# Kernel tuning notes

Hardware: AMD Instinct MI355X
Metric: run time of the kernel (lower is better)

Reference implementation:

```python
"""One inference step of a conditioned hybrid decoder trunk (DEPTH layers), prompt and sample groups sharing one set of weights.

Each layer: adaLN-modulated RMSNorm -> one combined input projection whose columns are partitioned among
  A) sliding-window grouped-query softmax attention (window 128, learned per-head sinks, shared T5 relative bias),
  B) RetNet retention (xPos-style rotation, fixed multi-scale per-head decay, chunkwise recurrent form, per-head RMS norm, swish gate),
  C) Mamba-2 SSD mixer (depthwise causal conv on x/B/C, grouped B/C, chunked scan, D skip, gated grouped RMSNorm),
  and three per-channel sigmoid merge gates; branches (each D_MODEL wide) are gated, summed and sent through one output projection;
  adaLN gate + residual; then adaLN-modulated RMSNorm -> squared-ReLU MLP -> adaLN gate + residual. Final RMSNorm.

Inputs: x_prompt (BATCH, SEQ, D_MODEL), x_sample (DEC_BATCH, DEC_SEQ, D_MODEL),
  cache_win_k / cache_win_v (DEPTH, DEC_BATCH, WIN_BUF, HA_KV, HD_A) with WIN_BUF = min(WINDOW, PAST_LEN), rows in position order PAST_LEN-WIN_BUF .. PAST_LEN-1,
  state_ret (DEPTH, DEC_BATCH, HB, DK_B, DV_B), state_ssm (DEPTH, DEC_BATCH, HC, HD_C, N_C), state_conv (DEPTH, DEC_BATCH, CONV_W-1, CONV_DIM),
  c_prompt (BATCH, D_MODEL), c_sample (DEC_BATCH, D_MODEL), then weights.
Output tuple: (y_prompt (BATCH, SEQ, D_MODEL), y_sample (DEC_BATCH, DEC_SEQ, D_MODEL),
  win_k_prompt (DEPTH, BATCH, WINDOW, HA_KV, HD_A), win_v_prompt (same), ret_prompt (DEPTH, BATCH, HB, DK_B, DV_B),
  ssm_prompt (DEPTH, BATCH, HC, HD_C, N_C), conv_prompt (DEPTH, BATCH, CONV_W-1, CONV_DIM),
  win_k_sample (DEPTH, DEC_BATCH, WIN_BUF, HA_KV, HD_A), win_v_sample (same), ret_sample (DEPTH, DEC_BATCH, HB, DK_B, DV_B),
  ssm_sample (DEPTH, DEC_BATCH, HC, HD_C, N_C), conv_sample (DEPTH, DEC_BATCH, CONV_W-1, CONV_DIM)).
"""
import math
import jax, jax.numpy as jnp
from jax import lax

D_MODEL = 1024
BATCH = 16
SEQ = 2048
DEPTH = 2
DEC_BATCH = 128
DEC_SEQ = 1
PAST_LEN = 16384

WINDOW = 128
HA_Q = 16
HA_KV = 4
HD_A = D_MODEL // HA_Q
NUM_BUCKETS = 32
MAX_DISTANCE = WINDOW
HB = 8
DK_B = (D_MODEL // 2) // HB
DV_B = D_MODEL // HB
RET_CHUNK = 128
D_INNER_C = D_MODEL
HD_C = 64
HC = D_INNER_C // HD_C
N_C = 128
G_C = 2
CONV_W = 4
CONV_DIM = D_INNER_C + 2 * G_C * N_C
SSD_CHUNK = 128
D_FF = 4 * D_MODEL
EPS = 1e-6
SPLIT_SIZES = (HA_Q * HD_A, HA_KV * HD_A, HA_KV * HD_A,
               HB * DK_B, HB * DK_B, HB * DV_B, HB * DV_B,
               D_INNER_C, CONV_DIM, HC, 3 * D_MODEL)
D_IN = sum(SPLIT_SIZES)


F32 = jnp.float32


def _rmsnorm(x, w):
    xf = x.astype(F32)
    y = xf * lax.rsqrt(jnp.mean(xf * xf, axis=-1, keepdims=True) + EPS)
    return (y * w.astype(F32)).astype(x.dtype)


def _rms(x):
    xf = x.astype(F32)
    return xf * lax.rsqrt(jnp.mean(xf * xf, axis=-1, keepdims=True) + EPS)


def _split_proj(z):
    out = []
    start = 0
    for s in SPLIT_SIZES:
        out.append(z[..., start:start + s])
        start += s
    return out


def _t5_bucket(dist):
    max_exact = NUM_BUCKETS // 2
    n = jnp.maximum(dist, 0)
    nf = jnp.maximum(n, 1).astype(F32)
    large = max_exact + (jnp.log(nf / max_exact) / math.log(MAX_DISTANCE / max_exact)
                         * (NUM_BUCKETS - max_exact)).astype(jnp.int32)
    large = jnp.minimum(large, NUM_BUCKETS - 1)
    return jnp.where(n < max_exact, n, large)


def _window_attn(q, k, v, dist, valid, sinks, rel_table):
    G = HA_Q // HA_KV
    qg = q.reshape(q.shape[:-2] + (HA_KV, G, HD_A)).astype(F32)
    s = jnp.einsum('...qkgd,...skd->...kgqs', qg, k.astype(F32)) * (HD_A ** -0.5)
    bias = rel_table.astype(F32)[_t5_bucket(dist)]
    bias = jnp.moveaxis(bias, -1, -3)
    bias = bias.reshape((HA_KV, G) + bias.shape[-2:])
    s = jnp.where(valid[..., None, None, :, :], s + bias, -jnp.inf)
    sink = sinks.astype(F32).reshape(HA_KV, G, 1, 1)
    m = jnp.maximum(jnp.max(s, axis=-1, keepdims=True), sink)
    p = jnp.exp(s - m)
    p = p / (jnp.sum(p, axis=-1, keepdims=True) + jnp.exp(sink - m))
    o = jnp.einsum('...kgqs,...skd->...qkgd', p, v.astype(F32))
    return o.reshape(o.shape[:-3] + (HA_Q * HD_A,))


def _attn_prompt(q, k, v, sinks, rel_table):
    B, T = q.shape[0], q.shape[1]
    nb = T // WINDOW
    qb = q.reshape(B, nb, WINDOW, HA_Q, HD_A)
    pad = jnp.zeros((B, WINDOW, HA_KV, HD_A), k.dtype)
    kb = jnp.concatenate([pad, k], axis=1).reshape(B, nb + 1, WINDOW, HA_KV, HD_A)
    vb = jnp.concatenate([pad.astype(v.dtype), v], axis=1).reshape(B, nb + 1, WINDOW, HA_KV, HD_A)
    kk = jnp.concatenate([kb[:, :-1], kb[:, 1:]], axis=2)
    vv = jnp.concatenate([vb[:, :-1], vb[:, 1:]], axis=2)
    qi = jnp.arange(WINDOW)
    kj = jnp.arange(2 * WINDOW) - WINDOW
    dist = qi[:, None] - kj[None, :]
    kpos = jnp.arange(nb)[:, None] * WINDOW + kj[None, :]
    valid = (dist >= 0) & (dist < WINDOW) & (kpos[:, None, :] >= 0)
    o = _window_attn(qb, kk, vv, dist, valid, sinks, rel_table)
    return o.reshape(B, T, HA_Q * HD_A)


def _attn_sample(q, k_new, v_new, k_buf, v_buf, sinks, rel_table):
    Wb = k_buf.shape[1]
    T = q.shape[1]
    kk = jnp.concatenate([k_buf.astype(k_new.dtype), k_new], axis=1)
    vv = jnp.concatenate([v_buf.astype(v_new.dtype), v_new], axis=1)
    qpos = PAST_LEN + jnp.arange(T)
    kpos = PAST_LEN - Wb + jnp.arange(Wb + T)
    dist = qpos[:, None] - kpos[None, :]
    valid = (dist >= 0) & (dist < WINDOW)
    o = _window_attn(q, kk, vv, dist, valid, sinks, rel_table)
    return o, kk[:, T:], vv[:, T:]


def _xpos_rotate(x, pos):
    d = x.shape[-1]
    theta = 1.0 / (10000.0 ** jnp.linspace(0.0, 1.0, d // 2, dtype=F32))
    ang = pos.astype(F32)[:, None] * theta[None, :]
    sin = jnp.sin(ang)[:, None, :]
    cos = jnp.cos(ang)[:, None, :]
    x1, x2 = x[..., 0::2], x[..., 1::2]
    return jnp.stack([x1 * cos - x2 * sin, x1 * sin + x2 * cos], axis=-1).reshape(x.shape)


def _retention_chunk(S, q, k, v, log_gamma):
    L = q.shape[1]
    i = jnp.arange(L, dtype=F32)
    diff = i[:, None] - i[None, :]
    decay = jnp.where(diff >= 0, jnp.exp(log_gamma[:, None, None] * jnp.maximum(diff, 0.0)), 0.0)
    inner = jnp.einsum('blhd,bmhd->bhlm', q, k) * decay
    o = jnp.einsum('bhlm,bmhe->blhe', inner, v)
    q_dec = jnp.exp(log_gamma[None, :] * (i[:, None] + 1.0))
    o = o + jnp.einsum('blhd,bhde->blhe', q * q_dec[None, :, :, None], S)
    k_dec = jnp.exp(log_gamma[None, :] * (L - 1.0 - i[:, None]))
    S_new = (jnp.exp(log_gamma * L)[None, :, None, None] * S
             + jnp.einsum('blhd,blhe->bhde', k * k_dec[None, :, :, None], v))
    return S_new, o


def _ssd_chunk(h, x, dt, Bm, Cm, A):
    L = x.shape[1]
    acum = jnp.cumsum(dt * A, axis=1)
    seg = acum[:, :, None, :] - acum[:, None, :, :]
    causal = (jnp.arange(L)[:, None] >= jnp.arange(L)[None, :])[None, :, :, None]
    Lmat = jnp.where(causal, jnp.exp(jnp.where(causal, seg, 0.0)), 0.0)
    Bh = jnp.repeat(Bm, HC // G_C, axis=2)
    Ch = jnp.repeat(Cm, HC // G_C, axis=2)
    cb = jnp.einsum('bihn,bjhn->bijh', Ch, Bh)
    y = jnp.einsum('bijh,bjh,bjhp->bihp', cb * Lmat, dt, x)
    y = y + jnp.einsum('bihn,bhpn->bihp', Ch * jnp.exp(acum)[..., None], h)
    w = jnp.exp(acum[:, -1:, :] - acum) * dt
    h_new = (jnp.exp(acum[:, -1, :])[:, :, None, None] * h
             + jnp.einsum('bjh,bjhp,bjhn->bhpn', w, x, Bh))
    return h_new, y


def _scan_chunks(step, carry, xs, chunk):
    B, T = xs[0].shape[0], xs[0].shape[1]
    nc = T // chunk
    xs_c = tuple(jnp.moveaxis(a.reshape((B, nc, chunk) + a.shape[2:]), 1, 0) for a in xs)
    carry, ys = lax.scan(lambda c, xx: step(c, *xx), carry, xs_c)
    ys = jnp.moveaxis(ys, 0, 1)
    return carry, ys.reshape((B, T) + ys.shape[3:])


def _dwconv(xpad, w, b):
    T = xpad.shape[1] - (CONV_W - 1)
    out = b
    for i in range(CONV_W):
        out = out + xpad[:, i:i + T] * w[i]
    return out


def _layer(x, c, p, rel_table, state, is_prompt):
    (sinks, n1, n2, aw, ab, w_in, cw, cbias, dtb, alog, dsk, snw, w_out, w_up, w_down) = p
    B_, T = x.shape[0], x.shape[1]
    xdt = x.dtype
    mod = jnp.dot(jax.nn.silu(c), aw) + ab
    sh1, sc1, g1, sh2, sc2, g2 = jnp.split(mod[:, None, :], 6, axis=-1)
    h = _rmsnorm(x, n1) * (1 + sc1) + sh1
    aq, ak, av, bq, bk, bv, bg, cz, cxbc, cdt, gts = _split_proj(jnp.dot(h, w_in))

    aq = aq.reshape(B_, T, HA_Q, HD_A)
    ak = ak.reshape(B_, T, HA_KV, HD_A)
    av = av.reshape(B_, T, HA_KV, HD_A)
    if is_prompt:
        oa = _attn_prompt(aq, ak, av, sinks, rel_table)
        kbuf, vbuf = ak[:, T - WINDOW:], av[:, T - WINDOW:]
    else:
        oa, kbuf, vbuf = _attn_sample(aq, ak, av, state[0], state[1], sinks, rel_table)

    pos = (0 if is_prompt else PAST_LEN) + jnp.arange(T)
    log_gamma = jnp.log(1.0 - 2.0 ** (-5.0 - jnp.arange(HB, dtype=F32)))
    qb = _xpos_rotate(bq.reshape(B_, T, HB, DK_B).astype(F32), pos)
    kb = _xpos_rotate(bk.reshape(B_, T, HB, DK_B).astype(F32) * (DK_B ** -0.5), pos)
    vb = bv.reshape(B_, T, HB, DV_B).astype(F32)
    ret_step = lambda S, q, k, v: _retention_chunk(S, q, k, v, log_gamma)
    if is_prompt:
        S_ret, ob = _scan_chunks(ret_step, jnp.zeros((B_, HB, DK_B, DV_B), F32), (qb, kb, vb), RET_CHUNK)
    else:
        S_ret, ob = ret_step(state[2].astype(F32), qb, kb, vb)
    ob = jax.nn.silu(bg.astype(F32)) * _rms(ob).reshape(B_, T, HB * DV_B)

    if is_prompt:
        hist = jnp.zeros((B_, CONV_W - 1, CONV_DIM), cxbc.dtype)
    else:
        hist = state[4].astype(cxbc.dtype)
    xpad = jnp.concatenate([hist, cxbc], axis=1)
    conv_new = xpad[:, T:]
    xbc = jax.nn.silu(_dwconv(xpad, cw, cbias).astype(F32))
    xc = xbc[..., :D_INNER_C].reshape(B_, T, HC, HD_C)
    Bc = xbc[..., D_INNER_C:D_INNER_C + G_C * N_C].reshape(B_, T, G_C, N_C)
    Cc = xbc[..., D_INNER_C + G_C * N_C:].reshape(B_, T, G_C, N_C)
    dtc = jax.nn.softplus(cdt.astype(F32) + dtb.astype(F32))
    A = -jnp.exp(alog.astype(F32))
    ssd_step = lambda hs, xx, dd, bb, cc: _ssd_chunk(hs, xx, dd, bb, cc, A)
    if is_prompt:
        h_ssm, yc = _scan_chunks(ssd_step, jnp.zeros((B_, HC, HD_C, N_C), F32), (xc, dtc, Bc, Cc), SSD_CHUNK)
    else:
        h_ssm, yc = ssd_step(state[3].astype(F32), xc, dtc, Bc, Cc)
    yc = yc + dsk.astype(F32)[:, None] * xc
    yc = yc.reshape(B_, T, D_INNER_C) * jax.nn.silu(cz.astype(F32))
    oc = _rms(yc.reshape(B_, T, G_C, D_INNER_C // G_C)).reshape(B_, T, D_INNER_C) * snw.astype(F32)

    ga, gb, gc = jnp.split(jax.nn.sigmoid(gts.astype(F32)), 3, axis=-1)
    mix = (ga * oa + gb * ob + gc * oc).astype(xdt)
    x = x + g1 * jnp.dot(mix, w_out)

    h2 = _rmsnorm(x, n2) * (1 + sc2) + sh2
    x = x + g2 * jnp.dot(jnp.square(jax.nn.relu(jnp.dot(h2, w_up))), w_down)

    if is_prompt:
        dts = (xdt, xdt, xdt, xdt, xdt)
    else:
        dts = tuple(s.dtype for s in state)
    new_state = (kbuf.astype(dts[0]), vbuf.astype(dts[1]), S_ret.astype(dts[2]),
                 h_ssm.astype(dts[3]), conv_new.astype(dts[4]))
    return x, new_state


def setup_inputs(seed: int = 0) -> dict:
    key = jax.random.key(seed)
    ks = jax.random.split(key, 32)
    nrm = lambda k, shape, s: jax.random.normal(k, shape, F32) * s
    win_buf = min(WINDOW, PAST_LEN)
    dt0 = jnp.exp(jax.random.uniform(ks[20], (DEPTH, HC), F32, math.log(1e-3), math.log(1e-1)))
    return {
        "x_prompt": nrm(ks[0], (BATCH, SEQ, D_MODEL), 1.0),
        "x_sample": nrm(ks[1], (DEC_BATCH, DEC_SEQ, D_MODEL), 1.0),
        "cache_win_k": nrm(ks[2], (DEPTH, DEC_BATCH, win_buf, HA_KV, HD_A), 1.0),
        "cache_win_v": nrm(ks[3], (DEPTH, DEC_BATCH, win_buf, HA_KV, HD_A), 1.0),
        "state_ret": nrm(ks[4], (DEPTH, DEC_BATCH, HB, DK_B, DV_B), 0.1),
        "state_ssm": nrm(ks[5], (DEPTH, DEC_BATCH, HC, HD_C, N_C), 0.1),
        "state_conv": nrm(ks[6], (DEPTH, DEC_BATCH, CONV_W - 1, CONV_DIM), 1.0),
        "c_prompt": nrm(ks[7], (BATCH, D_MODEL), 1.0),
        "c_sample": nrm(ks[8], (DEC_BATCH, D_MODEL), 1.0),
        "rel_bias_table": nrm(ks[9], (NUM_BUCKETS, HA_Q), 0.5),
        "attn_sinks": nrm(ks[10], (DEPTH, HA_Q), 1.0),
        "norm1_w": 1.0 + nrm(ks[11], (DEPTH, D_MODEL), 0.01),
        "norm2_w": 1.0 + nrm(ks[12], (DEPTH, D_MODEL), 0.01),
        "ada_w": nrm(ks[13], (DEPTH, D_MODEL, 6 * D_MODEL), 0.5 * D_MODEL ** -0.5),
        "ada_b": nrm(ks[14], (DEPTH, 6 * D_MODEL), 0.02),
        "w_in": nrm(ks[15], (DEPTH, D_MODEL, D_IN), D_MODEL ** -0.5),
        "conv_w": nrm(ks[16], (DEPTH, CONV_W, CONV_DIM), CONV_W ** -0.5),
        "conv_b": nrm(ks[17], (DEPTH, CONV_DIM), 0.02),
        "dt_bias": dt0 + jnp.log(-jnp.expm1(-dt0)),
        "A_log": jnp.log(jax.random.uniform(ks[18], (DEPTH, HC), F32, 1.0, 16.0)),
        "D_skip": 1.0 + nrm(ks[19], (DEPTH, HC), 0.1),
        "ssm_norm_w": 1.0 + nrm(ks[21], (DEPTH, D_INNER_C), 0.01),
        "w_out": nrm(ks[22], (DEPTH, D_MODEL, D_MODEL), D_MODEL ** -0.5),
        "w_up": nrm(ks[23], (DEPTH, D_MODEL, D_FF), D_MODEL ** -0.5),
        "w_down": nrm(ks[24], (DEPTH, D_FF, D_MODEL), D_FF ** -0.5),
        "final_norm_w": 1.0 + nrm(ks[25], (D_MODEL,), 0.01),
    }


def reference(x_prompt, x_sample, cache_win_k, cache_win_v, state_ret, state_ssm, state_conv,
              c_prompt, c_sample, rel_bias_table, attn_sinks, norm1_w, norm2_w, ada_w, ada_b,
              w_in, conv_w, conv_b, dt_bias, A_log, D_skip, ssm_norm_w, w_out, w_up, w_down,
              final_norm_w):
    xp, xs = x_prompt, x_sample
    sp, ss = [], []
    for l in range(DEPTH):
        p = (attn_sinks[l], norm1_w[l], norm2_w[l], ada_w[l], ada_b[l], w_in[l], conv_w[l], conv_b[l],
             dt_bias[l], A_log[l], D_skip[l], ssm_norm_w[l], w_out[l], w_up[l], w_down[l])
        xp, st_p = _layer(xp, c_prompt, p, rel_bias_table, None, True)
        xs, st_s = _layer(xs, c_sample, p, rel_bias_table,
                          (cache_win_k[l], cache_win_v[l], state_ret[l], state_ssm[l], state_conv[l]), False)
        sp.append(st_p)
        ss.append(st_s)
    stk = lambda sts, i: jnp.stack([s[i] for s in sts], axis=0)
    y_prompt = _rmsnorm(xp, final_norm_w)
    y_sample = _rmsnorm(xs, final_norm_w)
    return (y_prompt, y_sample,
            stk(sp, 0), stk(sp, 1), stk(sp, 2), stk(sp, 3), stk(sp, 4),
            stk(ss, 0), stk(ss, 1), stk(ss, 2), stk(ss, 3), stk(ss, 4))
```

## Files before the change

### kernel.hip

```cpp
#include <hip/hip_runtime.h>
#include <hip/hip_bf16.h>
#include <hip/hip_cooperative_groups.h>
#include <cstdio>
namespace cg = cooperative_groups;

#ifndef FUSED
#define FUSED 1
#endif

typedef unsigned short u16;
using bf16 = __hip_bfloat16;
using bf16x8 = __attribute__((ext_vector_type(8))) short;
using s16x4  = __attribute__((ext_vector_type(4))) short;
using f32x4  = __attribute__((ext_vector_type(4))) float;
using f32x16 = __attribute__((ext_vector_type(16))) float;
using u32x4  = __attribute__((ext_vector_type(4))) unsigned;
using u32x2  = __attribute__((ext_vector_type(2))) unsigned;
#define DI __device__ __forceinline__

constexpr int D = 1024, DIN = 10256, ZS = 10496, DFF = 4096;
constexpr int MPROMPT = 32768, MVALID = 32896;
constexpr int HALF_ROWS = 16384, ZROWS = 16640;
constexpr int C_AQ = 0, C_AK = 1024, C_AV = 1280, C_BQ = 1536, C_BK = 2048, C_BV = 2560, C_BG = 3584, C_CZ = 4608,
              C_CX = 5632, C_DT = 7168, C_GA = 7184, C_GB = 8208, C_GC = 9232;
constexpr int MODS = 12288;
constexpr float EPS = 1e-6f;
constexpr int NT = 512;

constexpr size_t O_YP = 0, O_YS = O_YP + 33554432, O_WKP = O_YS + 131072, O_WVP = O_WKP + 1048576, O_RETP = O_WVP + 1048576,
                 O_SSMP = O_RETP + 2097152, O_CONVP = O_SSMP + 4194304, O_WKS = O_CONVP + 147456, O_WVS = O_WKS + 8388608,
                 O_RETS = O_WVS + 8388608, O_SSMS = O_RETS + 16777216, O_CONVS = O_SSMS + 33554432;
constexpr size_t WS_CTR = 0, WS_BT = 256, WS_SC = 16384, WS_MOD = WS_SC + 524288, WS_AWT = WS_MOD + 7077888,
                 WS_WIN = WS_AWT + 25165824, WS_WOUT = WS_WIN + 42991616, WS_WUP = WS_WOUT + 4194304, WS_WDN = WS_WUP + 16777216,
                 WS_H = WS_WDN + 16777216, WS_YC = WS_H + 34078720, WS_Z = WS_YC + 34078720, WS_XBC = WS_Z + 349306880,
                 WS_DT = WS_XBC + 51118080, WS_SS1 = WS_DT + 1064960, WS_SS2 = WS_SS1 + 66560, WS_C1 = WS_SS2 + 66560,
                 WS_C2 = WS_C1 + 6045696, WS_SHB = WS_C2 + 4718592, WS_END = WS_SHB + 1572864;
constexpr int LDS_BYTES = 147456;

struct Params {
  const float *x_prompt, *x_sample, *cache_k, *cache_v, *state_ret, *state_ssm, *state_conv, *c_prompt, *c_sample, *rel, *sinks,
      *n1, *n2, *ada_w, *ada_b, *w_in, *conv_w, *conv_b, *dt_bias, *A_log, *D_skip, *snw, *w_out, *w_up, *w_down, *fnw;
  float* out; unsigned char* ws; int ph_lo, ph_hi;
};

typedef float f32x2v __attribute__((ext_vector_type(2)));
typedef __bf16 bf16x2v __attribute__((ext_vector_type(2)));
DI unsigned pack2(float a, float b) { f32x2v v = {a, b}; return __builtin_bit_cast(unsigned, __builtin_convertvector(v, bf16x2v)); }
DI u16 f2bf(float x) { return (u16)(pack2(x, 0.f) & 0xffffu); }
DI float bf2f(u16 h) { return __uint_as_float(((unsigned)h) << 16); }
DI float bfs(short h) { return __uint_as_float(((unsigned)(u16)h) << 16); }
DI bf16x8 ld8(const u16* p) { return *reinterpret_cast<const bf16x8*>(p); }
DI void st8(u16* p, bf16x8 v) { *reinterpret_cast<bf16x8*>(p) = v; }
DI bf16x8 cat4(s16x4 lo, s16x4 hi) { return __builtin_shufflevector(lo, hi, 0, 1, 2, 3, 4, 5, 6, 7); }
DI f32x16 zero16() { f32x16 v; _Pragma("unroll") for (int i = 0; i < 16; ++i) v[i] = 0.f; return v; }
DI int crow(int i, int h) { return (i & 3) + 8 * (i >> 2) + 4 * h; }
#define MFMA32(a, b, c) __builtin_amdgcn_mfma_f32_32x32x16_bf16((a), (b), (c), 0, 0, 0)
template <int S> DI bf16x8 packP(const f32x16& x) {
  u32x4 p; p[0] = pack2(x[8 * S], x[8 * S + 1]); p[1] = pack2(x[8 * S + 2], x[8 * S + 3]);
  p[2] = pack2(x[8 * S + 4], x[8 * S + 5]); p[3] = pack2(x[8 * S + 6], x[8 * S + 7]);
  return __builtin_bit_cast(bf16x8, p);
}
DI bf16x8 pack8(const float* v) {
  u32x4 p; p[0] = pack2(v[0], v[1]); p[1] = pack2(v[2], v[3]); p[2] = pack2(v[4], v[5]); p[3] = pack2(v[6], v[7]);
  return __builtin_bit_cast(bf16x8, p);
}
DI void st4bf(u16* p, float a, float b, float c, float d) { u32x2 v; v[0] = pack2(a, b); v[1] = pack2(c, d); *reinterpret_cast<u32x2*>(p) = v; }
DI float siluf(float x) { return x / (1.f + __expf(-x)); }
DI float sigmf(float x) { return 1.f / (1.f + __expf(-x)); }
DI float softplusf(float x) { return x > 20.f ? x : log1pf(expf(x)); }
DI int otid() { int t = threadIdx.x; asm volatile("" : "+v"(t)); return t; }
template <class T> DI T* optr(T* p) { asm volatile("" : "+s"(p)); return p; }
DI int modrow(int r) { return r < MPROMPT ? (r >> 11) : 16 + (r - MPROMPT); }
DI void sincos_rev(float ang, float& s, float& c) {
  float k = rintf(ang * 0.15915494309189535f);
  float red = fmaf(-k, 6.28318548202514648f, ang);
  red = fmaf(-k, -1.7484555e-7f, red);
  float fr = red * 0.15915494309189535f;
  s = __builtin_amdgcn_sinf(fr); c = __builtin_amdgcn_cosf(fr);
}

constexpr int BM = 256, BK = 64, HALFT = 128, HT = HALFT * BK;
DI int lds_byte(int r, int c) { int st = (r >> 4) * 2 + (c >> 5), rr = r & 15, cc = c & 31, ob = rr * 64 + cc * 2; return st * 1024 + (ob ^ (((ob >> 9) & 1) << 5)); }
DI void stage_rc(int b, int& R, int& C) { int st = b / 1024, sb = b % 1024, swz = sb ^ (((sb >> 9) & 1) << 5); R = (st >> 1) * 16 + swz / 64; C = (st & 1) * 32 + (swz % 64) / 2; }

struct Epi {
  int kind;
  u16* c16; int ldc;
  int rb, nv;
  const float* res_p; const float* res_s;
  float* xout;
  const float* mod; int goff;
  float* modout; const float* ada_b;
  u16* shb;
  float* cout;
  int fuse;
  const float* fw; int fsc; u16* fa; float* fss;
  int cons;
  const float* css; const float* cc; int ccld;
};

#define LAS __attribute__((address_space(3)))
constexpr int HTB = HALFT * BK * 2;
DI void epilogue(const f32x4 (&acc)[2][2][4][2], const Epi& E, int brow, int bcol, int wr, int wc, int fr, int fq, int at) {
  const int col0 = bcol + wc * 32 + fq * 4;
  const int row0 = brow + wr * 64 + fr;
  const bool ptile = (E.rb + brow + 255) < MPROMPT;
  const int pb = (E.rb + brow) >> 11;
#define ECOL(j) (col0 + ((j) >> 1) * HALFT + ((j) & 1) * 16)
#define EROW(g) (row0 + ((g) >> 2) * HALFT + ((g) & 3) * 16)
#define EACC(g, j) acc[(g) >> 2][(j) >> 1][(g) & 3][(j) & 1]
  if (E.kind <= 1) {
    float ssv[8]; f32x4 cv[4];
    if (E.cons) {
      _Pragma("unroll") for (int g = 0; g < 8; ++g) ssv[g] = E.css[EROW(g)];
      if (ptile) { _Pragma("unroll") for (int j = 0; j < 4; ++j) cv[j] = *reinterpret_cast<const f32x4*>(E.cc + (size_t)pb * E.ccld + ECOL(j)); }
    }
    _Pragma("unroll") for (int g = 0; g < 8; ++g) {
      const int row = EROW(g);
      float rsv = 1.f;
      if (E.cons) {
        rsv = rsqrtf(ssv[g] * (1.f / D) + EPS);
        if (!ptile) { const int mrc = min(modrow(E.rb + row), 143);
          _Pragma("unroll") for (int j = 0; j < 4; ++j) cv[j] = *reinterpret_cast<const f32x4*>(E.cc + (size_t)mrc * E.ccld + ECOL(j)); }
      }
      _Pragma("unroll") for (int j = 0; j < 4; ++j) {
        f32x4 v = EACC(g, j);
        if (E.cons) v = v * rsv + cv[j];
        if (E.kind == 1) { _Pragma("unroll") for (int q = 0; q < 4; ++q) { const float a = fmaxf(v[q], 0.f); v[q] = a * a; } }
        st4bf(E.c16 + (size_t)row * E.ldc + ECOL(j), v[0], v[1], v[2], v[3]);
      }
    }
  } else if (E.kind == 2) {
    if (at) {
      _Pragma("unroll") for (int g = 0; g < 8; ++g) {
        const int row = EROW(g);
        if (row < E.nv) {
          const int r = E.rb + row;
          _Pragma("unroll") for (int j = 0; j < 4; ++j) {
            const f32x4 gg = *reinterpret_cast<const f32x4*>(E.mod + (size_t)modrow(r) * MODS + E.goff + ECOL(j));
            const f32x4 v = EACC(g, j);
            float* xp = E.xout + (size_t)r * D + ECOL(j);
            _Pragma("unroll") for (int q = 0; q < 4; ++q) unsafeAtomicAdd(xp + q, gg[q] * v[q]);
          }
        }
      }
    } else {
      f32x4 g4[4], w4[4], s4[4], xc[4], xq[4];
      const float* mrow0 = E.mod + (size_t)pb * MODS;
      if (ptile) { _Pragma("unroll") for (int j = 0; j < 4; ++j) { g4[j] = *reinterpret_cast<const f32x4*>(mrow0 + E.goff + ECOL(j));
          if (E.fuse) s4[j] = *reinterpret_cast<const f32x4*>(mrow0 + E.fsc + ECOL(j)); } }
      if (E.fuse) { _Pragma("unroll") for (int j = 0; j < 4; ++j) w4[j] = *reinterpret_cast<const f32x4*>(E.fw + ECOL(j)); }
#define LOADX(g, dst) do { const int _row = EROW(g); const int _r = E.rb + _row; \
        const float* _rs = (_r < MPROMPT) ? (E.res_p + (size_t)_r * D) : (E.res_s + (size_t)(_r - MPROMPT) * D); \
        _Pragma("unroll") for (int j = 0; j < 4; ++j) dst[j] = (_row < E.nv) ? *reinterpret_cast<const f32x4*>(_rs + ECOL(j)) : (f32x4){0.f, 0.f, 0.f, 0.f}; } while (0)
      LOADX(0, xc);
      _Pragma("unroll") for (int g = 0; g < 8; ++g) {
        const int row = EROW(g); const int r = E.rb + row; const bool ok = row < E.nv;
        if (g + 1 < 8) LOADX(g + 1, xq);
        if (!ptile && ok) { const float* mr = E.mod + (size_t)modrow(r) * MODS;
          _Pragma("unroll") for (int j = 0; j < 4; ++j) { g4[j] = *reinterpret_cast<const f32x4*>(mr + E.goff + ECOL(j)); if (E.fuse) s4[j] = *reinterpret_cast<const f32x4*>(mr + E.fsc + ECOL(j)); } }
        float ssq = 0.f;
        if (ok) {
          _Pragma("unroll") for (int j = 0; j < 4; ++j) {
            const f32x4 xn = xc[j] + g4[j] * EACC(g, j);
            *reinterpret_cast<f32x4*>(E.xout + (size_t)r * D + ECOL(j)) = xn;
            if (E.fuse) {
              const f32x4 a = xn * w4[j] * (s4[j] + 1.f);
              st4bf(E.fa + (size_t)row * D + ECOL(j), a[0], a[1], a[2], a[3]);
              ssq += xn[0] * xn[0] + xn[1] * xn[1] + xn[2] * xn[2] + xn[3] * xn[3];
            }
          }
        }
        if (E.fuse) {
          ssq += __shfl_xor(ssq, 16); ssq += __shfl_xor(ssq, 32);
          if (fq == 0 && ok) unsafeAtomicAdd(E.fss + row, ssq);
        }
        _Pragma("unroll") for (int j = 0; j < 4; ++j) xc[j] = xq[j];
      }
#undef LOADX
    }
  } else if (E.kind == 3) {
    _Pragma("unroll") for (int g = 0; g < 8; ++g) {
      const int row = EROW(g);
      if (row < 144) {
        _Pragma("unroll") for (int j = 0; j < 4; ++j) {
          const int col = ECOL(j);
          const f32x4 bb = *reinterpret_cast<const f32x4*>(E.ada_b + col);
          const f32x4 o = EACC(g, j) + bb;
          *reinterpret_cast<f32x4*>(E.modout + (size_t)row * MODS + col) = o;
          const int ch = col >> 10;
          const int sl = (ch == 6) ? 0 : (ch == 3) ? 1 : (ch == 9) ? 2 : -1;
          if (sl >= 0) st4bf(E.shb + ((size_t)sl * 256 + row) * D + (col & 1023), o[0], o[1], o[2], o[3]);
        }
      }
    }
  } else {
    _Pragma("unroll") for (int g = 0; g < 8; ++g) {
      const int row = EROW(g);
      if (row < 144) { _Pragma("unroll") for (int j = 0; j < 4; ++j) *reinterpret_cast<f32x4*>(E.cout + (size_t)row * E.ldc + ECOL(j)) = EACC(g, j); }
    }
  }
#undef ECOL
#undef EROW
#undef EACC
}

DI void tile_of(int tile, int ntm, int ntn, int& pm, int& pn) {
  const int nig = 8 * ntn, gid = tile / nig, fm = gid * 8, gsz = min(ntm - fm, 8);
  pm = fm + ((tile % nig) % gsz); pn = (tile % nig) / gsz;
}

DI void gemm_phase(char* shm_, const bf16* __restrict__ Ag, const bf16* __restrict__ Btg, int K, int ntm, int ntn, const Epi& E, int split, int toff) {
  LAS unsigned char* lds = (LAS unsigned char*)shm_;
  const int tid = otid(), wid = __builtin_amdgcn_readfirstlane(tid >> 6), lane = tid & 63, wr = wid >> 2, wc = wid & 3, fr = lane & 15, fq = lane >> 4;
  const int ntk = K / BK;
  const int ntmf = split ? ntm - 1 : ntm, nfull = ntmf * ntn;
  const int G = gridDim.x, ntiles = nfull + (split ? ntn * (K / 256) : 0);
  const int bxr = (G % 8 == 0) ? (int)((blockIdx.x % 8) * (G / 8) + blockIdx.x / 8) : (int)blockIdx.x;
  unsigned voffA[2];
  _Pragma("unroll") for (int i = 0; i < 2; ++i) { int R, C; stage_rc(tid * 16 + i * 8192, R, C); voffA[i] = (unsigned)(R * K + C) * 2u; }
  const size_t kstep = (size_t)(BK * 2), hstep = (size_t)HALFT * K * 2, tstep = 2 * hstep;
  const unsigned ldsw = (unsigned)wid * 1024u;
  const int aoff = lds_byte(wr * 64 + fr, fq * 8), boff = lds_byte(wc * 32 + fr, fq * 8);
#define PSA(b, h) (((b) * 2 + (h)) * HTB)
#define PSB(b, h) ((4 + (b) * 2 + (h)) * HTB)
#define PSTAGE(bufoff, gbase) do { _Pragma("unroll") for (int _i = 0; _i < 2; ++_i) \
    __builtin_amdgcn_global_load_lds((const unsigned*)((const char*)(gbase) + voffA[_i]), (LAS unsigned*)(lds + (bufoff) + ldsw + _i * 8192), 16, 0, 0); } while (0)
#define PLDA(dst, b, h) do { _Pragma("unroll") for (int m = 0; m < 4; ++m) _Pragma("unroll") for (int k = 0; k < 2; ++k) dst[m][k] = *(const LAS bf16x8*)(lds + PSA(b, h) + aoff + m * 2048 + k * 1024); } while (0)
#define PLDB(dst, b, h) do { _Pragma("unroll") for (int n = 0; n < 2; ++n) _Pragma("unroll") for (int k = 0; k < 2; ++k) dst[n][k] = *(const LAS bf16x8*)(lds + PSB(b, h) + boff + n * 2048 + k * 1024); } while (0)
#define PMMA(ai, bj, At, Bq) do { __builtin_amdgcn_s_setprio(1); _Pragma("unroll") for (int m = 0; m < 4; ++m) _Pragma("unroll") for (int n = 0; n < 2; ++n) _Pragma("unroll") for (int k = 0; k < 2; ++k) \
    acc[ai][bj][m][n] = __builtin_amdgcn_mfma_f32_16x16x32_bf16(Bq[n][k], At[m][k], acc[ai][bj][m][n], 0, 0, 0); __builtin_amdgcn_s_setprio(0); } while (0)
#define WAIT_V(n) asm volatile("s_waitcnt vmcnt(" #n ")" ::: "memory")
#define WAIT_L(n) asm volatile("s_waitcnt lgkmcnt(" #n ")" ::: "memory")
#define BAR __builtin_amdgcn_s_barrier()
#define SCHED __builtin_amdgcn_sched_barrier(0)
  int tile = bxr - toff;
  if (tile < 0 || tile >= ntiles) return;
#define UNIT_OF(u, PM, PN, K0, NTU, AT) do { if ((u) < nfull) { tile_of((u), ntmf, ntn, PM, PN); K0 = 0; NTU = ntk; AT = 0; } \
    else { const int _s = (u) - nfull; PN = _s % ntn; PM = ntmf; K0 = (_s / ntn) * 256; NTU = 4; AT = 1; } } while (0)
  int pm, pn, k0, nt, at; UNIT_OF(tile, pm, pn, k0, nt, at);
  f32x4 acc[2][2][4][2];
  _Pragma("unroll") for (int a = 0; a < 2; ++a) _Pragma("unroll") for (int b = 0; b < 2; ++b) _Pragma("unroll") for (int m = 0; m < 4; ++m) _Pragma("unroll") for (int n = 0; n < 2; ++n) acc[a][b][m][n] = (f32x4){0.f, 0.f, 0.f, 0.f};
  bf16x8 At[4][2], B0[2][2], B1[2][2];
  const char* cA = (const char*)Ag + (size_t)pm * tstep + (size_t)k0 * 2; const char* cB = (const char*)Btg + (size_t)pn * tstep + (size_t)k0 * 2;
  PSTAGE(PSB(0, 0), cB); PSTAGE(PSA(0, 0), cA); PSTAGE(PSB(0, 1), cB + hstep); PSTAGE(PSA(0, 1), cA + hstep);
  if (wr == 1) BAR;
  WAIT_V(4); BAR;
  PSTAGE(PSB(1, 0), cB + kstep); PSTAGE(PSA(1, 0), cA + kstep); PSTAGE(PSB(1, 1), cB + hstep + kstep);
  WAIT_V(6); BAR;
  for (;;) {
    const int ntile = tile + G;
    const bool has_next = ntile < ntiles;
    int npm = pm, npn = pn, nk0 = k0, nnt = nt, nat = at; if (has_next) UNIT_OF(ntile, npm, npn, nk0, nnt, nat);
    const char* nA = has_next ? (const char*)Ag + (size_t)npm * tstep + (size_t)nk0 * 2 : cA; const char* nB = has_next ? (const char*)Btg + (size_t)npn * tstep + (size_t)nk0 * 2 : cB;
    for (int t = 0; t < nt; t += 2) {
      const bool last = (t == nt - 2);
      const char* a1 = cA + (size_t)(t + 1) * kstep;
      const char* a2 = last ? nA : cA + (size_t)(t + 2) * kstep; const char* b2 = last ? nB : cB + (size_t)(t + 2) * kstep;
      const char* a3 = a2 + kstep; const char* b3 = b2 + kstep;
      PLDB(B0, 0, 0); SCHED; PLDA(At, 0, 0); PSTAGE(PSA(1, 1), a1 + hstep);
      WAIT_L(8); BAR; WAIT_L(0); PMMA(0, 0, At, B0); BAR; SCHED;
      PLDB(B1, 0, 1); PSTAGE(PSB(0, 0), b2);
      BAR; WAIT_L(0); PMMA(0, 1, At, B1); BAR;
      PLDA(At, 0, 1); PSTAGE(PSA(0, 0), a2);
      BAR; WAIT_L(0); PMMA(1, 0, At, B0); BAR; SCHED;
      PSTAGE(PSB(0, 1), b2 + hstep);
      WAIT_V(6); BAR; PMMA(1, 1, At, B1); BAR;
      PLDB(B0, 1, 0); SCHED; PLDA(At, 1, 0); PSTAGE(PSA(0, 1), a2 + hstep);
      WAIT_L(8); BAR; WAIT_L(0); PMMA(0, 0, At, B0); BAR; SCHED;
      PLDB(B1, 1, 1); PSTAGE(PSB(1, 0), b3);
      BAR; WAIT_L(0); PMMA(0, 1, At, B1); BAR;
      PLDA(At, 1, 1); PSTAGE(PSA(1, 0), a3);
      BAR; WAIT_L(0); PMMA(1, 0, At, B0); BAR; SCHED;
      PSTAGE(PSB(1, 1), b3 + hstep);
      WAIT_V(6); BAR; PMMA(1, 1, At, B1); BAR;
    }
    epilogue(acc, E, pm * BM, pn * BM, wr, wc, fr, fq, at);
    if (!has_next) break;
    _Pragma("unroll") for (int a = 0; a < 2; ++a) _Pragma("unroll") for (int b = 0; b < 2; ++b) _Pragma("unroll") for (int m = 0; m < 4; ++m) _Pragma("unroll") for (int n = 0; n < 2; ++n) acc[a][b][m][n] = (f32x4){0.f, 0.f, 0.f, 0.f};
    tile = ntile; pm = npm; pn = npn; k0 = nk0; nt = nnt; at = nat; cA = nA; cB = nB;
  }
  WAIT_V(0);
  if (wr == 0) BAR;
  BAR;
}

struct TJob { const float* src; u16* dst; int K, N, tk, tn; };
DI TJob tjob_of(const Params& P, unsigned char* ws, int job) {
  TJob J; const int l = job / 6464; int j = job % 6464;
  if (j < 2624) { J.src = P.w_in + (size_t)l * D * DIN; J.dst = (u16*)(ws + WS_WIN) + (size_t)l * ZS * D; J.K = D; J.N = DIN; J.tk = j / 164; J.tn = j % 164; }
  else if ((j -= 2624) < 256) { J.src = P.w_out + (size_t)l * D * D; J.dst = (u16*)(ws + WS_WOUT) + (size_t)l * D * D; J.K = D; J.N = D; J.tk = j / 16; J.tn = j % 16; }
  else if ((j -= 256) < 1024) { J.src = P.w_up + (size_t)l * D * DFF; J.dst = (u16*)(ws + WS_WUP) + (size_t)l * DFF * D; J.K = D; J.N = DFF; J.tk = j / 64; J.tn = j % 64; }
  else if ((j -= 1024) < 1024) { J.src = P.w_down + (size_t)l * DFF * D; J.dst = (u16*)(ws + WS_WDN) + (size_t)l * D * DFF; J.K = DFF; J.N = D; J.tk = j / 16; J.tn = j % 16; }
  else { j -= 1024; J.src = P.ada_w + (size_t)l * D * 6144; J.dst = (u16*)(ws + WS_AWT) + (size_t)l * 6144 * D; J.K = D; J.N = 6144; J.tk = j / 96; J.tn = j % 96; }
  return J;
}
DI void tjob_load(const TJob& J, int tid, f32x4 (&v)[2]) {
  const int nn = (tid & 15) * 4, n = J.tn * 64 + nn;
  _Pragma("unroll") for (int i = 0; i < 2; ++i) { const int kk = (tid >> 4) + 32 * i;
    v[i] = (n < J.N) ? *reinterpret_cast<const f32x4*>(J.src + (size_t)(J.tk * 64 + kk) * J.N + n) : (f32x4){0.f, 0.f, 0.f, 0.f}; }
}

DI void prep_phase(char* shm, const Params& P) {
  float* tl = (float*)shm;
  unsigned char* ws = optr(P.ws);
  int bx_ = blockIdx.x; asm volatile("" : "+s"(bx_));
  int G_ = gridDim.x; asm volatile("" : "+s"(G_));
  const int G = G_, bx = bx_, tid = otid();
  const int njobs = 2 * 6464;
  if (bx < njobs) {
    f32x4 v[2];
    { const TJob J0 = tjob_of(P, ws, bx); tjob_load(J0, tid, v); }
    _Pragma("unroll 1") for (int job = bx; job < njobs; job += G) {
      __syncthreads();
      { const int nn = (tid & 15) * 4; _Pragma("unroll") for (int i = 0; i < 2; ++i) { const int kk = (tid >> 4) + 32 * i;
          _Pragma("unroll") for (int q = 0; q < 4; ++q) tl[kk * 65 + nn + q] = v[i][q]; } }
      if (job + G < njobs) { const TJob Jn = tjob_of(P, ws, job + G); tjob_load(Jn, tid, v); }
      __syncthreads();
      { const TJob Jc = tjob_of(P, ws, job);
        const int nn = tid >> 3, kp = tid & 7; float o[8]; _Pragma("unroll") for (int j = 0; j < 8; ++j) o[j] = tl[(kp * 8 + j) * 65 + nn];
        st8(Jc.dst + (size_t)(Jc.tn * 64 + nn) * Jc.K + Jc.tk * 64 + kp * 8, pack8(o)); }
    }
  }
  { unsigned* shb = (unsigned*)(ws + WS_SHB); _Pragma("unroll 1") for (int e = bx * NT + tid; e < 3 * 256 * 1024 / 2; e += G * NT) shb[e] = 0u; }
  u16* sc = (u16*)(ws + WS_SC);
  _Pragma("unroll 1") for (int e = bx * NT + tid; e < 256 * 1024; e += G * NT) {
    int row = e >> 10, c = e & 1023; float v = 0.f;
    if (row < 16) v = siluf(P.c_prompt[row * D + c]); else if (row < 144) v = siluf(P.c_sample[(row - 16) * D + c]);
    sc[e] = f2bf(v);
  }
  if (bx == 0) {
    float* bt = (float*)(ws + WS_BT);
    for (int e = tid; e < 128 * 16; e += NT) {
      int n = e >> 4, hd = e & 15; int bk;
      if (n < 16) bk = n; else { float nf = (float)n; int lg = 16 + (int)(logf(nf / 16.f) / 2.0794415416798357f * 16.f); bk = lg < 31 ? lg : 31; }
      bt[e] = P.rel[bk * 16 + hd];
    }
  }
}

DI void norm_phase(const Params& P, int l, int hf, int which  , bool from_input) {
  const int RB = hf * HALF_ROWS, NV = hf ? 16512 : 16384, NR = hf ? 16640 : 16384;
  const int tid = otid(); const int w = tid >> 6, lane = tid & 63;
  u16* H = (u16*)(optr(P.ws) + WS_H);
  const float* mod = (const float*)(optr(P.ws) + WS_MOD);
  const float* nw = (which ? P.n2 : P.n1) + l * D;
  const int stride = gridDim.x * 8;
  f32x4 nx[4];
#define NORM_SRC(lrow) (from_input ? ((RB + (lrow)) < MPROMPT ? P.x_prompt + (size_t)(RB + (lrow)) * D : P.x_sample + (size_t)(RB + (lrow) - MPROMPT) * D) : P.out + (size_t)(RB + (lrow)) * D)
  f32x4 nsh[4], nsc[4], nw4[4];
  _Pragma("unroll") for (int k = 0; k < 4; ++k) nw4[k] = *reinterpret_cast<const f32x4*>(nw + lane * 4 + 256 * k);
#define NORM_LOAD(lrow) do { const float* _xr = NORM_SRC(lrow); const float* _mr = mod + (size_t)modrow(RB + (lrow)) * MODS + l * 6144 + which * 3072; \
    _Pragma("unroll") for (int k = 0; k < 4; ++k) { nx[k] = *reinterpret_cast<const f32x4*>(_xr + lane * 4 + 256 * k); nsh[k] = *reinterpret_cast<const f32x4*>(_mr + lane * 4 + 256 * k); nsc[k] = *reinterpret_cast<const f32x4*>(_mr + 1024 + lane * 4 + 256 * k); } } while (0)
  int lr = blockIdx.x * 8 + w;
  if (lr < NV) NORM_LOAD(lr);
  _Pragma("unroll 1") for (; lr < NR; lr += stride) {
    u16* hrow = H + (size_t)lr * D;
    if (lr >= NV) { _Pragma("unroll") for (int k = 0; k < 4; ++k) st4bf(hrow + lane * 4 + 256 * k, 0.f, 0.f, 0.f, 0.f); continue; }
    const int r = RB + lr;
    f32x4 x[4], csh[4], csc[4]; float ss = 0.f;
    _Pragma("unroll") for (int k = 0; k < 4; ++k) { x[k] = nx[k]; csh[k] = nsh[k]; csc[k] = nsc[k]; ss += x[k][0] * x[k][0] + x[k][1] * x[k][1] + x[k][2] * x[k][2] + x[k][3] * x[k][3]; }
    if (lr + stride < NV) NORM_LOAD(lr + stride);
    for (int o = 32; o >= 1; o >>= 1) ss += __shfl_xor(ss, o);
    const float rs = rsqrtf(ss * (1.f / D) + EPS);
    if (from_input && r >= MPROMPT) { _Pragma("unroll") for (int k = 0; k < 4; ++k) *reinterpret_cast<f32x4*>(P.out + (size_t)r * D + lane * 4 + 256 * k) = x[k]; }
    _Pragma("unroll") for (int k = 0; k < 4; ++k) {
      const int c = lane * 4 + 256 * k;
      f32x4 y = x[k] * rs * nw4[k] * (csc[k] + 1.f) + csh[k];
      st4bf(hrow + c, y[0], y[1], y[2], y[3]);
    }
  }
}

DI void final_norm_phase(const Params& P) {
  const int tid = otid(); const int w = tid >> 6, lane = tid & 63;
  const int stride = gridDim.x * 8;
  f32x4 nx[4], fw4[4];
  _Pragma("unroll") for (int k = 0; k < 4; ++k) fw4[k] = *reinterpret_cast<const f32x4*>(P.fnw + lane * 4 + 256 * k);
  int r = blockIdx.x * 8 + w;
  if (r < MVALID) { _Pragma("unroll") for (int k = 0; k < 4; ++k) nx[k] = *reinterpret_cast<const f32x4*>(P.out + (size_t)r * D + lane * 4 + 256 * k); }
  _Pragma("unroll 1") for (; r < MVALID; r += stride) {
    float* xr = P.out + (size_t)r * D;
    f32x4 x[4]; float ss = 0.f;
    _Pragma("unroll") for (int k = 0; k < 4; ++k) { x[k] = nx[k]; ss += x[k][0] * x[k][0] + x[k][1] * x[k][1] + x[k][2] * x[k][2] + x[k][3] * x[k][3]; }
    if (r + stride < MVALID) { _Pragma("unroll") for (int k = 0; k < 4; ++k) nx[k] = *reinterpret_cast<const f32x4*>(P.out + (size_t)(r + stride) * D + lane * 4 + 256 * k); }
    for (int o = 32; o >= 1; o >>= 1) ss += __shfl_xor(ss, o);
    const float rs = rsqrtf(ss * (1.f / D) + EPS);
    _Pragma("unroll") for (int k = 0; k < 4; ++k) { const int c = lane * 4 + 256 * k; *reinterpret_cast<f32x4*>(xr + c) = x[k] * rs * fw4[k]; }
  }
}

DI void conv_phase(const Params& P, int l, int hf) {
  const int tid = otid();
  const u16* Z = (const u16*)(optr(P.ws) + WS_Z);
  u16* XBC = (u16*)(optr(P.ws) + WS_XBC);
  float* DT = (float*)(optr(P.ws) + WS_DT);
  const float* cw = P.conv_w + (size_t)l * 4 * 1536;
  const float* cb = P.conv_b + (size_t)l * 1536;
  const int nstrips = 16384 / 32;
  for (int sp = blockIdx.x * 2; sp < nstrips; sp += gridDim.x * 2) {
    if (tid < 384) {
      const int part = tid % 192, strip = sp + tid / 192, ch0 = part * 8;
      const int lr0 = strip * 32;
      float w[4][8], bias[8];
      _Pragma("unroll") for (int i = 0; i < 4; ++i) { const f32x4 a = *reinterpret_cast<const f32x4*>(cw + i * 1536 + ch0), b = *reinterpret_cast<const f32x4*>(cw + i * 1536 + ch0 + 4);
        _Pragma("unroll") for (int j = 0; j < 4; ++j) { w[i][j] = a[j]; w[i][4 + j] = b[j]; } }
      { const f32x4 a = *reinterpret_cast<const f32x4*>(cb + ch0), b = *reinterpret_cast<const f32x4*>(cb + ch0 + 4);
        _Pragma("unroll") for (int j = 0; j < 4; ++j) { bias[j] = a[j]; bias[4 + j] = b[j]; } }
      bf16x8 h0, h1, h2;
      const u16* zp = Z + (size_t)lr0 * ZS + C_CX + ch0;
      if ((lr0 & 2047) == 0) { _Pragma("unroll") for (int j = 0; j < 8; ++j) { h0[j] = 0; h1[j] = 0; h2[j] = 0; } }
      else { h0 = ld8(zp - 3 * (size_t)ZS); h1 = ld8(zp - 2 * (size_t)ZS); h2 = ld8(zp - (size_t)ZS); }
      u16* xo = XBC + (size_t)lr0 * 1536 + ch0;
      _Pragma("unroll 1") for (int rb = 0; rb < 32; rb += 8) {
        bf16x8 cur[8];
        _Pragma("unroll") for (int k = 0; k < 8; ++k) cur[k] = ld8(zp + (size_t)(rb + k) * ZS);
        _Pragma("unroll") for (int k = 0; k < 8; ++k) {
          float a[8];
          _Pragma("unroll") for (int j = 0; j < 8; ++j) a[j] = siluf(bias[j] + w[0][j] * bfs(h0[j]) + w[1][j] * bfs(h1[j]) + w[2][j] * bfs(h2[j]) + w[3][j] * bfs(cur[k][j]));
          st8(xo + (size_t)(rb + k) * 1536, pack8(a));
          h0 = h1; h1 = h2; h2 = cur[k];
        }
      }
    } else {
      const int t = tid - 384;
      u16 zv[8];
      _Pragma("unroll") for (int k = 0; k < 8; ++k) { const int u = t + 128 * k; zv[k] = Z[(size_t)(sp * 32 + (u >> 4)) * ZS + C_DT + (u & 15)]; }
      const float dtb = P.dt_bias[l * 16 + (t & 15)];
      _Pragma("unroll") for (int k = 0; k < 8; ++k) { const int u = t + 128 * k; DT[(size_t)(sp * 32 + (u >> 4)) * 16 + (u & 15)] = softplusf(bf2f(zv[k]) + dtb); }
    }
  }
}

DI void mix_phase(const Params& P, int l, int hf) {
  const int NV = hf ? 16512 : 16384, NR = hf ? 16640 : 16384;
  const int tid = otid(); const int w = tid >> 6, lane = tid & 63;
  u16* H = (u16*)(optr(P.ws) + WS_H);
  const u16* Z = (const u16*)(optr(P.ws) + WS_Z);
  const u16* YC = (const u16*)(optr(P.ws) + WS_YC);
  const float* snw = P.snw + l * D;
  bf16x8 nob[2], ny[2], ncz[2], noa[2], nbg[2], nga[2], ngb[2], ngc[2];
#define MIX_LOAD(row) do { const u16* zr = Z + (size_t)(row) * ZS + lane * 8; const u16* yr = YC + (size_t)(row) * D + lane * 8; \
    _Pragma("unroll") for (int k = 0; k < 2; ++k) { \
      nob[k] = ld8(zr + C_BV + 512 * k); ny[k] = ld8(yr + 512 * k); ncz[k] = ld8(zr + C_CZ + 512 * k); noa[k] = ld8(zr + C_AQ + 512 * k); \
      nbg[k] = ld8(zr + C_BG + 512 * k); nga[k] = ld8(zr + C_GA + 512 * k); ngb[k] = ld8(zr + C_GB + 512 * k); ngc[k] = ld8(zr + C_GC + 512 * k); } } while (0)
  const int stride = gridDim.x * 8;
  f32x4 snv[2][2];
  _Pragma("unroll") for (int k = 0; k < 2; ++k) { snv[k][0] = *reinterpret_cast<const f32x4*>(snw + lane * 8 + 512 * k); snv[k][1] = *reinterpret_cast<const f32x4*>(snw + lane * 8 + 512 * k + 4); }
  int lr = blockIdx.x * 8 + w;
  if (lr < NV) MIX_LOAD(lr);
  float* SS1 = (float*)(optr(P.ws) + WS_SS1); float* SS2 = (float*)(optr(P.ws) + WS_SS2);
  _Pragma("unroll 1") for (; lr < NR; lr += stride) {
    u16* hrow = H + (size_t)lr * D + lane * 8;
    if (lane == 0) { SS1[lr] = 0.f; SS2[lr] = 0.f; }
    if (lr >= NV) { _Pragma("unroll") for (int k = 0; k < 2; ++k) { st4bf(hrow + 512 * k, 0.f, 0.f, 0.f, 0.f); st4bf(hrow + 512 * k + 4, 0.f, 0.f, 0.f, 0.f); } continue; }
    bf16x8 vob[2], vy[2], vcz[2], voa[2], vbg[2], vga[2], vgb[2], vgc[2];
    _Pragma("unroll") for (int k = 0; k < 2; ++k) { vob[k] = nob[k]; vy[k] = ny[k]; vcz[k] = ncz[k]; voa[k] = noa[k]; vbg[k] = nbg[k]; vga[k] = nga[k]; vgb[k] = ngb[k]; vgc[k] = ngc[k]; }
    if (lr + stride < NV) MIX_LOAD(lr + stride);
    _Pragma("unroll") for (int k = 0; k < 2; ++k) {
      float ob[8], yg[8], so = 0.f, sy = 0.f;
      _Pragma("unroll") for (int j = 0; j < 8; ++j) { float o = bfs(vob[k][j]); ob[j] = o; so += o * o; float t = bfs(vy[k][j]) * siluf(bfs(vcz[k][j])); yg[j] = t; sy += t * t; }
      so += __shfl_xor(so, 1); so += __shfl_xor(so, 2); so += __shfl_xor(so, 4); so += __shfl_xor(so, 8);
      for (int o = 32; o >= 1; o >>= 1) sy += __shfl_xor(sy, o);
      const float ro = rsqrtf(so * (1.f / 128.f) + EPS), ry = rsqrtf(sy * (1.f / 512.f) + EPS);
      float m[8];
      const f32x4 s0 = snv[k][0], s1 = snv[k][1];
      _Pragma("unroll") for (int j = 0; j < 8; ++j) {
        const float obn = ob[j] * ro * siluf(bfs(vbg[k][j]));
        const float ocn = yg[j] * ry * (j < 4 ? s0[j & 3] : s1[j & 3]);
        m[j] = sigmf(bfs(vga[k][j])) * bfs(voa[k][j]) + sigmf(bfs(vgb[k][j])) * obn + sigmf(bfs(vgc[k][j])) * ocn;
      }
      st8(hrow + 512 * k, pack8(m));
    }
  }
}

DI void att_prompt_item(char* shm, const Params& P, int l, int hf, int b, int blk, int kvh) {
  u16* Ks = (u16*)shm;
  u16* Vt = Ks + 256 * 72;
  float* bias = (float*)(Vt + 64 * 268);
  u16* Z = (u16*)(optr(P.ws) + WS_Z);
  const float* bt = (const float*)(optr(P.ws) + WS_BT);
  const int tid = otid(), lane = tid & 63, w = tid >> 6;
  const int lr0 = b * 2048 + blk * 128 - hf * HALF_ROWS;
  const int g = w >> 1, qh = kvh * 4 + g, r = lane & 31, h = lane >> 5;
  bf16x8 qall[2][4];
  _Pragma("unroll") for (int qq = 0; qq < 2; ++qq) { const u16* qp = Z + (size_t)(lr0 + ((w & 1) * 2 + qq) * 32 + r) * ZS + C_AQ + qh * 64;
    _Pragma("unroll") for (int s = 0; s < 4; ++s) qall[qq][s] = ld8(qp + 16 * s + 8 * h); }
  const float sink = P.sinks[l * 16 + qh];
  const float btv = bt[(tid & 127) * 16 + kvh * 4 + (tid >> 7)];
  __syncthreads();
  {
    bf16x8 kr[4], vr[4];
    _Pragma("unroll") for (int it = 0; it < 4; ++it) { const int c = tid + it * NT, key = c >> 3, part = c & 7;
      if (blk > 0 || key >= 128) { const u16* src = Z + (size_t)(lr0 - 128 + key) * ZS; kr[it] = ld8(src + C_AK + kvh * 64 + part * 8); vr[it] = ld8(src + C_AV + kvh * 64 + part * 8); }
      else { _Pragma("unroll") for (int j = 0; j < 8; ++j) { kr[it][j] = 0; vr[it][j] = 0; } } }
    _Pragma("unroll") for (int it = 0; it < 4; ++it) { const int c = tid + it * NT, key = c >> 3, part = c & 7;
      st8(Ks + key * 72 + part * 8, kr[it]);
      _Pragma("unroll") for (int jj = 0; jj < 8; ++jj) Vt[(part * 8 + jj) * 268 + key] = (u16)vr[it][jj]; }
  }
  { const int g3 = tid >> 7, dist = tid & 127; bias[g3 * 192 + 32 + dist] = btv * 1.4426950408889634f;
    if (tid < 256) { const int g2 = tid >> 6, k = tid & 63; bias[g2 * 192 + (k < 32 ? k : 128 + k)] = 0.f; } }
  __syncthreads();
  _Pragma("unroll") for (int qq = 0; qq < 2; ++qq) {
    const int qt = (w & 1) * 2 + qq, qi = qt * 32 + r;
    u16* qrow = Z + (size_t)(lr0 + qi) * ZS + C_AQ + qh * 64;
    bf16x8 qf[4];
    _Pragma("unroll") for (int s = 0; s < 4; ++s) qf[s] = qall[qq][s];
    f32x16 O0 = zero16(), O1 = zero16();
    float m = sink * 1.4426950408889634f, lsum = 1.f;
    const int kt0 = (blk == 0) ? 4 : qt;
    _Pragma("unroll 1") for (int kt = kt0; kt <= qt + 4; ++kt) {
      f32x16 S = zero16();
      _Pragma("unroll") for (int s = 0; s < 4; ++s) { const bf16x8 kf = ld8(Ks + (kt * 32 + r) * 72 + 16 * s + 8 * h); S = MFMA32(kf, qf[s], S); }
      const float* bp = bias + g * 192 + 32 + (qi - 32 * kt + 128 - 4 * h);
      float mloc = -INFINITY;
      _Pragma("unroll") for (int i = 0; i < 16; ++i) S[i] = fmaf(S[i], 0.125f * 1.4426950408889634f, bp[-((i & 3) + 8 * (i >> 2))]);
      if (kt == qt) { _Pragma("unroll") for (int i = 0; i < 16; ++i) S[i] = (crow(i, h) > r) ? S[i] : -INFINITY; }
      if (kt == qt + 4) { _Pragma("unroll") for (int i = 0; i < 16; ++i) S[i] = (crow(i, h) <= r) ? S[i] : -INFINITY; }
      _Pragma("unroll") for (int i = 0; i < 16; ++i) mloc = fmaxf(mloc, S[i]);
      mloc = fmaxf(mloc, __shfl_xor(mloc, 32));
      const float mnew = fmaxf(m, mloc), alpha = __builtin_amdgcn_exp2f(m - mnew);
      float ps = 0.f;
      _Pragma("unroll") for (int i = 0; i < 16; ++i) { const float p = __builtin_amdgcn_exp2f(S[i] - mnew); S[i] = p; ps += p; }
      ps += __shfl_xor(ps, 32);
      lsum = lsum * alpha + ps; m = mnew;
      _Pragma("unroll") for (int i = 0; i < 16; ++i) { O0[i] *= alpha; O1[i] *= alpha; }
      const bf16x8 p0 = packP<0>(S), p1 = packP<1>(S);
      { const u16* vp = Vt + (r) * 268 + kt * 32 + 4 * h;
        O0 = MFMA32(cat4(*(const s16x4*)vp, *(const s16x4*)(vp + 8)), p0, O0);
        O0 = MFMA32(cat4(*(const s16x4*)(vp + 16), *(const s16x4*)(vp + 24)), p1, O0); }
      { const u16* vp = Vt + (32 + r) * 268 + kt * 32 + 4 * h;
        O1 = MFMA32(cat4(*(const s16x4*)vp, *(const s16x4*)(vp + 8)), p0, O1);
        O1 = MFMA32(cat4(*(const s16x4*)(vp + 16), *(const s16x4*)(vp + 24)), p1, O1); }
    }
    const float inv = 1.f / lsum;
    _Pragma("unroll") for (int gq = 0; gq < 4; ++gq) {
      st4bf(qrow + 8 * gq + 4 * h, O0[4 * gq] * inv, O0[4 * gq + 1] * inv, O0[4 * gq + 2] * inv, O0[4 * gq + 3] * inv);
      st4bf(qrow + 32 + 8 * gq + 4 * h, O1[4 * gq] * inv, O1[4 * gq + 1] * inv, O1[4 * gq + 2] * inv, O1[4 * gq + 3] * inv);
    }
  }
  if (blk == 15) {
    float* wk = P.out + O_WKP + (size_t)(l * 16 + b) * 128 * 256 + kvh * 64;
    float* wv = P.out + O_WVP + (size_t)(l * 16 + b) * 128 * 256 + kvh * 64;
    for (int idx = tid; idx < 128 * 64; idx += NT) { const int j = idx >> 6, d = idx & 63; wk[j * 256 + d] = bf2f(Ks[(128 + j) * 72 + d]); wv[j * 256 + d] = bf2f(Vt[d * 268 + 128 + j]); }
  }
}

DI void ret_prompt_item(char* shm, const Params& P, int l, int hf, int b, int hd) {
  u16* QQ = (u16*)shm;
  u16* KK = QQ + 128 * 72;
  u16* KKt = KK + 128 * 72;
  u16* Vt = KKt + 64 * 136;
  u16* St = Vt + 128 * 136;
  float* th = (float*)(St + 128 * 72);
  u16* Z = (u16*)(optr(P.ws) + WS_Z);
  const int tid = otid(), lane = tid & 63, w = tid >> 6, r = lane & 31, hh = lane >> 5;
  const float log2g = log2f(1.f - exp2f(-5.f - (float)hd));
  const float g128 = exp2f(log2g * 128.f);
  __syncthreads();
  for (int e = tid; e < 128 * 72; e += NT) St[e] = 0;
  if (tid < 32) th[tid] = 1.f / powf(10000.f, (float)tid / 31.f);
  f32x16 Sacc = zero16();
  const int lt = w & 3, eh = w >> 2;
  bf16x8 qv[2], kv[2], vv[4];
#define RET_ISSUE(cc) do { const int _lr = b * 2048 + (cc) * 128 - hf * HALF_ROWS; \
    _Pragma("unroll") for (int it = 0; it < 2; ++it) { const int idx = tid + it * NT, row = idx & 127, part = idx >> 7; \
      const u16* zr = Z + (size_t)(_lr + row) * ZS; qv[it] = ld8(zr + C_BQ + hd * 64 + part * 8); kv[it] = ld8(zr + C_BK + hd * 64 + part * 8); } \
    _Pragma("unroll") for (int it = 0; it < 4; ++it) { const int idx = tid + it * NT, row = idx & 127, part = idx >> 7; \
      vv[it] = ld8(Z + (size_t)(_lr + row) * ZS + C_BV + hd * 128 + part * 8); } } while (0)
  RET_ISSUE(0);
  _Pragma("unroll 1") for (int c = 0; c < 16; ++c) {
    const int tok0 = c * 128;
    const int lrow0 = b * 2048 + tok0 - hf * HALF_ROWS;
    __syncthreads();
    {
      _Pragma("unroll") for (int it = 0; it < 2; ++it) {
        const int idx = tid + it * NT, row = idx & 127, part = idx >> 7;
        const float pos = (float)(tok0 + row);
        const float gq = exp2f(log2g * (float)(row + 1)), gk = 0.125f * exp2f(-log2g * (float)(row + 1));
        float qo[8], ko[8];
        _Pragma("unroll") for (int pr = 0; pr < 4; ++pr) {
          float sn, cs; sincos_rev(pos * th[part * 4 + pr], sn, cs);
          const float q1 = bfs(qv[it][2 * pr]), q2 = bfs(qv[it][2 * pr + 1]), k1 = bfs(kv[it][2 * pr]), k2 = bfs(kv[it][2 * pr + 1]);
          qo[2 * pr] = (q1 * cs - q2 * sn) * gq; qo[2 * pr + 1] = (q1 * sn + q2 * cs) * gq;
          ko[2 * pr] = (k1 * cs - k2 * sn) * gk; ko[2 * pr + 1] = (k1 * sn + k2 * cs) * gk;
        }
        st8(QQ + row * 72 + part * 8, pack8(qo));
        st8(KK + row * 72 + part * 8, pack8(ko));
        _Pragma("unroll") for (int jj = 0; jj < 8; ++jj) KKt[(part * 8 + jj) * 136 + row] = f2bf(ko[jj]);
      }
      _Pragma("unroll") for (int it = 0; it < 4; ++it) { const int idx = tid + it * NT, row = idx & 127, part = idx >> 7;
        _Pragma("unroll") for (int jj = 0; jj < 8; ++jj) Vt[(part * 8 + jj) * 136 + row] = (u16)vv[it][jj]; }
    }
    if (c + 1 < 16) RET_ISSUE(c + 1);
    __syncthreads();
    bf16x8 qf[4];
    _Pragma("unroll") for (int s = 0; s < 4; ++s) qf[s] = ld8(QQ + (lt * 32 + r) * 72 + 16 * s + 8 * hh);
    f32x16 O0 = zero16(), O1 = zero16();
    _Pragma("unroll") for (int s = 0; s < 4; ++s) {
      O0 = MFMA32(ld8(St + ((2 * eh) * 32 + r) * 72 + 16 * s + 8 * hh), qf[s], O0);
      O1 = MFMA32(ld8(St + ((2 * eh + 1) * 32 + r) * 72 + 16 * s + 8 * hh), qf[s], O1);
    }
    _Pragma("unroll 1") for (int mk = 0; mk <= lt; ++mk) {
      f32x16 Aa = zero16();
      _Pragma("unroll") for (int s = 0; s < 4; ++s) Aa = MFMA32(ld8(KK + (mk * 32 + r) * 72 + 16 * s + 8 * hh), qf[s], Aa);
      if (mk == lt) _Pragma("unroll") for (int i = 0; i < 16; ++i) if (crow(i, hh) > r) Aa[i] = 0.f;
      const bf16x8 p0 = packP<0>(Aa), p1 = packP<1>(Aa);
      { const u16* vp = Vt + ((2 * eh) * 32 + r) * 136 + mk * 32 + 4 * hh;
        O0 = MFMA32(cat4(*(const s16x4*)vp, *(const s16x4*)(vp + 8)), p0, O0);
        O0 = MFMA32(cat4(*(const s16x4*)(vp + 16), *(const s16x4*)(vp + 24)), p1, O0); }
      { const u16* vp = Vt + ((2 * eh + 1) * 32 + r) * 136 + mk * 32 + 4 * hh;
        O1 = MFMA32(cat4(*(const s16x4*)vp, *(const s16x4*)(vp + 8)), p0, O1);
        O1 = MFMA32(cat4(*(const s16x4*)(vp + 16), *(const s16x4*)(vp + 24)), p1, O1); }
    }
    { u16* orow = Z + (size_t)(lrow0 + lt * 32 + r) * ZS + C_BV + hd * 128 + (2 * eh) * 32;
      _Pragma("unroll") for (int gq = 0; gq < 4; ++gq) {
        st4bf(orow + 8 * gq + 4 * hh, O0[4 * gq], O0[4 * gq + 1], O0[4 * gq + 2], O0[4 * gq + 3]);
        st4bf(orow + 32 + 8 * gq + 4 * hh, O1[4 * gq], O1[4 * gq + 1], O1[4 * gq + 2], O1[4 * gq + 3]);
      } }
    _Pragma("unroll") for (int s = 0; s < 8; ++s)
      Sacc = MFMA32(ld8(Vt + (lt * 32 + r) * 136 + 16 * s + 8 * hh), ld8(KKt + (eh * 32 + r) * 136 + 16 * s + 8 * hh), Sacc);
    _Pragma("unroll") for (int i = 0; i < 16; ++i) Sacc[i] *= g128;
    __syncthreads();
    _Pragma("unroll") for (int i = 0; i < 16; ++i) St[(lt * 32 + crow(i, hh)) * 72 + eh * 32 + r] = f2bf(Sacc[i]);
  }
  float* so = P.out + O_RETP + (size_t)((l * 16 + b) * 8 + hd) * 8192 + (size_t)(eh * 32 + r) * 128 + lt * 32;
  _Pragma("unroll") for (int gq = 0; gq < 4; ++gq) *reinterpret_cast<f32x4*>(so + 8 * gq + 4 * hh) = (f32x4){Sacc[4 * gq], Sacc[4 * gq + 1], Sacc[4 * gq + 2], Sacc[4 * gq + 3]};
}

DI void ssd_prompt_item(char* shm, const Params& P, int l, int hf, int b, int hc) {
  u16* Bm = (u16*)shm;
  u16* Cm = Bm + 128 * 136;
  u16* Xs = Cm + 128 * 136;
  u16* XwT = Xs + 64 * 136;
  u16* Hs = XwT + 64 * 136;
  float* acum = (float*)(Hs + 64 * 136);
  float* dtv = acum + 128;
  float* tot = dtv + 128;
  const u16* Z = (const u16*)(optr(P.ws) + WS_Z);
  u16* YC = (u16*)(optr(P.ws) + WS_YC);
  const u16* XBC = (const u16*)(optr(P.ws) + WS_XBC);
  const float* DT = (const float*)(optr(P.ws) + WS_DT);
  const int tid = otid(), lane = tid & 63, w = tid >> 6, r = lane & 31, hh = lane >> 5;
  const int g = hc >> 3;
  const float Aneg = -expf(P.A_log[l * 16 + hc]), dtb = P.dt_bias[l * 16 + hc], dsk = P.D_skip[l * 16 + hc];
  const float* cw = P.conv_w + (size_t)l * 4 * 1536;
  const float* cb = P.conv_b + (size_t)l * 1536;
  const int lrowb = b * 2048 - hf * HALF_ROWS;
  __syncthreads();
  for (int e = tid; e < 64 * 136; e += NT) Hs[e] = 0;
  f32x16 Hacc = zero16();
  const int pt = w >> 2, it = w & 3;
  bf16x8 pB[4], pC[4], pX[2]; float pdt = 0.f;
#define SSD_ISSUE(cc) do { const int _t0 = (cc) * 128; \
    _Pragma("unroll") for (int itr = 0; itr < 4; ++itr) { const int idx = tid + itr * NT, row = idx >> 4, part = idx & 15; \
      const u16* _p = XBC + (size_t)(lrowb + _t0 + row) * 1536 + g * 128 + part * 8; pB[itr] = ld8(_p + 1024); pC[itr] = ld8(_p + 1280); } \
    _Pragma("unroll") for (int itr = 0; itr < 2; ++itr) { const int idx = tid + itr * NT, row = idx & 127, part = idx >> 7; \
      pX[itr] = ld8(XBC + (size_t)(lrowb + _t0 + row) * 1536 + hc * 64 + part * 8); } \
    if (tid < 128) pdt = DT[(size_t)(lrowb + _t0 + tid) * 16 + hc]; } while (0)
  SSD_ISSUE(0);
  _Pragma("unroll 1") for (int c = 0; c < 16; ++c) {
    const int tok0 = c * 128;
    bf16x8 xr[2]; xr[0] = pX[0]; xr[1] = pX[1];
    if (tid < 128) {
      const float dt = pdt;
      float v = dt * Aneg;
      for (int o = 1; o < 64; o <<= 1) { const float t = __shfl_up(v, o); if (lane >= o) v += t; }
      dtv[tid] = dt; acum[tid] = v;
      if (tid == 63) tot[0] = v;
    }
    _Pragma("unroll") for (int itr = 0; itr < 4; ++itr) { const int idx = tid + itr * NT, row = idx >> 4, part = idx & 15;
      st8(Bm + row * 136 + part * 8, pB[itr]); st8(Cm + row * 136 + part * 8, pC[itr]); }
    __syncthreads();
    if (tid >= 64 && tid < 128) acum[tid] += tot[0];
    __syncthreads();
    const float alast = acum[127];
    _Pragma("unroll") for (int itr = 0; itr < 2; ++itr) {
      const int idx = tid + itr * NT, row = idx & 127, part = idx >> 7;
      const float wj = __expf(alast - acum[row]) * dtv[row];
      _Pragma("unroll") for (int j = 0; j < 8; ++j) { const float xs = bfs(xr[itr][j]); Xs[(part * 8 + j) * 136 + row] = (u16)xr[itr][j]; XwT[(part * 8 + j) * 136 + row] = f2bf(xs * wj); }
    }
    if (c + 1 < 16) SSD_ISSUE(c + 1);
    __syncthreads();
    const u16* cfp = Cm + (it * 32 + r) * 136 + 8 * hh;
    f32x16 Y = zero16();
    _Pragma("unroll") for (int s = 0; s < 8; ++s) Y = MFMA32(ld8(Hs + (pt * 32 + r) * 136 + 16 * s + 8 * hh), ld8(cfp + 16 * s), Y);
    const float ai = acum[it * 32 + r];
    { const float ea = __expf(ai); _Pragma("unroll") for (int i = 0; i < 16; ++i) Y[i] *= ea; }
    _Pragma("unroll 1") for (int jt = 0; jt <= it; ++jt) {
      f32x16 Gm = zero16();
      _Pragma("unroll") for (int s = 0; s < 8; ++s) Gm = MFMA32(ld8(Bm + (jt * 32 + r) * 136 + 16 * s + 8 * hh), ld8(cfp + 16 * s), Gm);
      _Pragma("unroll") for (int i = 0; i < 16; ++i) {
        const int jl = crow(i, hh), j = jt * 32 + jl;
        const float v = Gm[i] * __expf(ai - acum[j]) * dtv[j];
        Gm[i] = (jt == it && jl > r) ? 0.f : v;
      }
      const bf16x8 p0 = packP<0>(Gm), p1 = packP<1>(Gm);
      const u16* xp = Xs + (pt * 32 + r) * 136 + jt * 32 + 4 * hh;
      Y = MFMA32(cat4(*(const s16x4*)xp, *(const s16x4*)(xp + 8)), p0, Y);
      Y = MFMA32(cat4(*(const s16x4*)(xp + 16), *(const s16x4*)(xp + 24)), p1, Y);
    }
    _Pragma("unroll") for (int i = 0; i < 16; ++i) Y[i] += dsk * bf2f(Xs[(pt * 32 + crow(i, hh)) * 136 + it * 32 + r]);
    { u16* yrow = YC + (size_t)(lrowb + tok0 + it * 32 + r) * D + hc * 64 + pt * 32;
      _Pragma("unroll") for (int gq = 0; gq < 4; ++gq) st4bf(yrow + 8 * gq + 4 * hh, Y[4 * gq], Y[4 * gq + 1], Y[4 * gq + 2], Y[4 * gq + 3]); }
    { const float dl = __expf(alast); _Pragma("unroll") for (int i = 0; i < 16; ++i) Hacc[i] *= dl; }
    _Pragma("unroll") for (int s = 0; s < 8; ++s) {
      const bf16x8 xf = ld8(XwT + (pt * 32 + r) * 136 + 16 * s + 8 * hh);
      const u16* bp = Bm + (16 * s + 8 * hh) * 136 + it * 32 + r;
      u32x4 pb;
      _Pragma("unroll") for (int q = 0; q < 4; ++q) pb[q] = (unsigned)bp[(2 * q) * 136] | ((unsigned)bp[(2 * q + 1) * 136] << 16);
      Hacc = MFMA32(xf, __builtin_bit_cast(bf16x8, pb), Hacc);
    }
    __syncthreads();
    _Pragma("unroll") for (int i = 0; i < 16; ++i) Hs[(pt * 32 + crow(i, hh)) * 136 + it * 32 + r] = f2bf(Hacc[i]);
  }
  { float* ho = P.out + O_SSMP + (size_t)((l * 16 + b) * 16 + hc) * 8192;
    _Pragma("unroll") for (int i = 0; i < 16; ++i) ho[(pt * 32 + crow(i, hh)) * 128 + it * 32 + r] = Hacc[i]; }
  { float* co = P.out + O_CONVP + (size_t)(l * 16 + b) * 3 * 1536;
    for (int e = tid; e < 3 * 64; e += NT) { const int i = e >> 6, ch = hc * 64 + (e & 63); co[i * 1536 + ch] = bf2f(Z[(size_t)(lrowb + 2045 + i) * ZS + C_CX + ch]); }
    if ((hc & 7) == 0) for (int e = tid; e < 3 * 256; e += NT) { const int i = e >> 8, q = e & 255; const int ch = (q < 128 ? 1024 : 1280 - 128) + g * 128 + q; co[i * 1536 + ch] = bf2f(Z[(size_t)(lrowb + 2045 + i) * ZS + C_CX + ch]); } }
}

DI void ssd_sample_item(char* shm, const Params& P, int l, int s, int g) {
  float* xs = (float*)shm;
  float* Bs = xs + 512;
  float* Cs = Bs + 128;
  float* dts = Cs + 128;
  const int tid = otid(), lane = tid & 63, w = tid >> 6;
  const int lr = MPROMPT + s - HALF_ROWS;
  const u16* zr = (const u16*)(optr(P.ws) + WS_Z) + (size_t)lr * ZS;
  u16* YC = (u16*)(optr(P.ws) + WS_YC) + (size_t)lr * D;
  const float* cw = P.conv_w + (size_t)l * 4 * 1536;
  const float* cb = P.conv_b + (size_t)l * 1536;
  const float* hist = P.state_conv + (size_t)(l * 128 + s) * 3 * 1536;
  float* cso = P.out + O_CONVS + (size_t)(l * 128 + s) * 3 * 1536;
  __syncthreads();
  for (int u = tid; u < 768; u += NT) {
    int ch; float* dst;
    if (u < 512) { ch = g * 512 + u; dst = xs + u; } else if (u < 640) { ch = 1024 + g * 128 + (u - 512); dst = Bs + (u - 512); } else { ch = 1280 + g * 128 + (u - 640); dst = Cs + (u - 640); }
    const float h0 = hist[ch], h1 = hist[1536 + ch], h2 = hist[2 * 1536 + ch], nw = bf2f(zr[C_CX + ch]);
    const float a = cb[ch] + cw[ch] * h0 + cw[1536 + ch] * h1 + cw[2 * 1536 + ch] * h2 + cw[3 * 1536 + ch] * nw;
    *dst = siluf(a);
    cso[ch] = h1; cso[1536 + ch] = h2; cso[2 * 1536 + ch] = nw;
  }
  if (tid < 8) { const int hc = g * 8 + tid; const float dt = softplusf(bf2f(zr[C_DT + hc]) + P.dt_bias[l * 16 + hc]); dts[tid] = dt; dts[8 + tid] = expf(dt * -expf(P.A_log[l * 16 + hc])); }
  __syncthreads();
  const int hc = g * 8 + w;
  const float dt = dts[w], dA = dts[8 + w], dsk = P.D_skip[l * 16 + hc];
  const float* hin = P.state_ssm + (size_t)((l * 128 + s) * 16 + hc) * 8192;
  float* hout = P.out + O_SSMS + (size_t)((l * 128 + s) * 16 + hc) * 8192;
  const int n4 = (lane & 31) * 4, psub = lane >> 5;
  const f32x4 Bv = *reinterpret_cast<const f32x4*>(Bs + n4), Cv = *reinterpret_cast<const f32x4*>(Cs + n4);
  {
    const int ib = 0;
    f32x4 hv[32];
    _Pragma("unroll") for (int k = 0; k < 32; ++k) hv[k] = __builtin_nontemporal_load(reinterpret_cast<const f32x4*>(hin + (k * 2 + psub) * 128 + n4));
    _Pragma("unroll") for (int k = 0; k < 32; ++k) {
      const int p = (ib * 16 + k) * 2 + psub;
      const float xv = xs[w * 64 + p];
      const f32x4 hn = hv[k] * dA + Bv * (dt * xv);
      __builtin_nontemporal_store(hn, reinterpret_cast<f32x4*>(hout + p * 128 + n4));
      float y = hn[0] * Cv[0] + hn[1] * Cv[1] + hn[2] * Cv[2] + hn[3] * Cv[3];
      for (int o = 16; o >= 1; o >>= 1) y += __shfl_xor(y, o);
      if ((lane & 31) == 0) YC[hc * 64 + p] = f2bf(y + dsk * xv);
    }
  }
}

DI void ret_sample_item(char* shm, const Params& P, int l, int s) {
  float* qk = (float*)shm;
  const int tid = otid(), lane = tid & 63, w = tid >> 6;
  const int lr = MPROMPT + s - HALF_ROWS;
  u16* zr = (u16*)(optr(P.ws) + WS_Z) + (size_t)lr * ZS;
  __syncthreads();
  const float gamma = 1.f - exp2f(-5.f - (float)w);
  if (lane < 32) {
    const float th = 1.f / powf(10000.f, (float)lane / 31.f);
    float sn, cs; sincos_rev(16384.f * th, sn, cs);
    const float q1 = bf2f(zr[C_BQ + w * 64 + 2 * lane]), q2 = bf2f(zr[C_BQ + w * 64 + 2 * lane + 1]);
    const float k1 = bf2f(zr[C_BK + w * 64 + 2 * lane]) * 0.125f, k2 = bf2f(zr[C_BK + w * 64 + 2 * lane + 1]) * 0.125f;
    qk[w * 128 + 2 * lane] = q1 * cs - q2 * sn; qk[w * 128 + 2 * lane + 1] = q1 * sn + q2 * cs;
    qk[w * 128 + 64 + 2 * lane] = k1 * cs - k2 * sn; qk[w * 128 + 64 + 2 * lane + 1] = k1 * sn + k2 * cs;
  }
  const int e4 = (lane & 31) * 4, dsub = lane >> 5;
  f32x4 v4;
  _Pragma("unroll") for (int j = 0; j < 4; ++j) v4[j] = bf2f(zr[C_BV + w * 128 + e4 + j]);
  __syncthreads();
  const float* Sin = P.state_ret + (size_t)((l * 128 + s) * 8 + w) * 8192;
  float* Sout = P.out + O_RETS + (size_t)((l * 128 + s) * 8 + w) * 8192;
  f32x4 o4 = (f32x4){0.f, 0.f, 0.f, 0.f};
  {
    const int ib = 0;
    f32x4 sv[32];
    _Pragma("unroll") for (int k = 0; k < 32; ++k) sv[k] = __builtin_nontemporal_load(reinterpret_cast<const f32x4*>(Sin + (k * 2 + dsub) * 128 + e4));
    _Pragma("unroll") for (int k = 0; k < 32; ++k) {
      const int d = (ib * 16 + k) * 2 + dsub;
      const f32x4 sn = sv[k] * gamma + v4 * qk[w * 128 + 64 + d];
      __builtin_nontemporal_store(sn, reinterpret_cast<f32x4*>(Sout + d * 128 + e4));
      o4 += sn * qk[w * 128 + d];
    }
  }
  _Pragma("unroll") for (int j = 0; j < 4; ++j) o4[j] += __shfl_xor(o4[j], 32);
  if (dsub == 0) st4bf(zr + C_BV + w * 128 + e4, o4[0], o4[1], o4[2], o4[3]);
}

DI void att_sample_item(char* shm, const Params& P, int l, int s) {
  float* Kc = (float*)shm;
  float* Vc = Kc + 129 * 65;
  float* qv = Vc + 129 * 65;
  float* sc = qv + 256;
  float* red = sc + 512;
  const int tid = otid(), lane = tid & 63, w = tid >> 6;
  const int lr = MPROMPT + s - HALF_ROWS;
  u16* zr = (u16*)(optr(P.ws) + WS_Z) + (size_t)lr * ZS;
  const float* bt = (const float*)(optr(P.ws) + WS_BT);
  const float* ck = P.cache_k + (size_t)(l * 128 + s) * 128 * 256;
  const float* cv = P.cache_v + (size_t)(l * 128 + s) * 128 * 256;
  float* ok = P.out + O_WKS + (size_t)(l * 128 + s) * 128 * 256;
  float* ov = P.out + O_WVS + (size_t)(l * 128 + s) * 128 * 256;
  _Pragma("unroll 1") for (int kvh = 0; kvh < 4; ++kvh) {
    __syncthreads();
    {
      const int d4 = (tid & 15) * 4;
      f32x4 kk[4], vv[4];
      _Pragma("unroll") for (int itr = 0; itr < 4; ++itr) { const int j = (tid >> 4) + 32 * itr;
        kk[itr] = __builtin_nontemporal_load(reinterpret_cast<const f32x4*>(ck + j * 256 + kvh * 64 + d4)); vv[itr] = __builtin_nontemporal_load(reinterpret_cast<const f32x4*>(cv + j * 256 + kvh * 64 + d4)); }
      _Pragma("unroll") for (int itr = 0; itr < 4; ++itr) { const int j = (tid >> 4) + 32 * itr;
        _Pragma("unroll") for (int q = 0; q < 4; ++q) { Kc[j * 65 + d4 + q] = kk[itr][q]; Vc[j * 65 + d4 + q] = vv[itr][q]; }
        if (j >= 1) { __builtin_nontemporal_store(kk[itr], reinterpret_cast<f32x4*>(ok + (j - 1) * 256 + kvh * 64 + d4)); __builtin_nontemporal_store(vv[itr], reinterpret_cast<f32x4*>(ov + (j - 1) * 256 + kvh * 64 + d4)); } }
    }
    if (tid < 64) { const float kn = bf2f(zr[C_AK + kvh * 64 + tid]), vn = bf2f(zr[C_AV + kvh * 64 + tid]); Kc[128 * 65 + tid] = kn; Vc[128 * 65 + tid] = vn; ok[127 * 256 + kvh * 64 + tid] = kn; ov[127 * 256 + kvh * 64 + tid] = vn; }
    if (tid < 256) qv[tid] = bf2f(zr[C_AQ + kvh * 256 + tid]);
    __syncthreads();
    const int g = tid >> 7, c = 1 + (tid & 127), qh = kvh * 4 + g;
    float dot = 0.f;
    _Pragma("unroll 1") for (int d = 0; d < 64; ++d) dot += qv[g * 64 + d] * Kc[c * 65 + d];
    const float score = dot * 0.125f + bt[(128 - c) * 16 + qh];
    float mx = score;
    for (int o = 32; o >= 1; o >>= 1) mx = fmaxf(mx, __shfl_xor(mx, o));
    if (lane == 0) red[w] = mx;
    __syncthreads();
    const float sink = P.sinks[l * 16 + qh];
    const float m = fmaxf(fmaxf(red[2 * g], red[2 * g + 1]), sink);
    const float e = __expf(score - m);
    float sm = e;
    for (int o = 32; o >= 1; o >>= 1) sm += __shfl_xor(sm, o);
    if (lane == 0) red[8 + w] = sm;
    __syncthreads();
    const float den = red[8 + 2 * g] + red[8 + 2 * g + 1] + __expf(sink - m);
    sc[g * 128 + (c - 1)] = e / den;
    __syncthreads();
    if (tid < 256) {
      const int g2 = tid >> 6, d = tid & 63; float o = 0.f;
      for (int cc = 1; cc <= 128; ++cc) o += sc[g2 * 128 + cc - 1] * Vc[cc * 65 + d];
      zr[C_AQ + (kvh * 4 + g2) * 64 + d] = f2bf(o);
    }
  }
}

DI void mixer_phase(char* shm, const Params& P, int l, int hf, int ph) {
  __shared__ int s_item;
  unsigned* ctr = (unsigned*)(optr(P.ws) + WS_CTR) + ph;
  const int nitems = 128 + 64 + 512 + (hf ? 512 : 0);
  __syncthreads();
  if (threadIdx.x == 0) s_item = (int)atomicAdd(ctr, 1u);
  __syncthreads();
  int it0 = s_item;
  while (it0 < nitems) {
    const bool small = it0 >= 192;
    int nxt = 0;
    if (small && threadIdx.x == 0) nxt = (int)atomicAdd(ctr, 1u);
    int it = it0;
    if (it < 128) { ssd_prompt_item(shm, P, l, hf, hf * 8 + (it >> 4), it & 15); }
    else if ((it -= 128) < 64) { ret_prompt_item(shm, P, l, hf, hf * 8 + (it >> 3), it & 7); }
    else if ((it -= 64) < 512) { att_prompt_item(shm, P, l, hf, hf * 8 + (it >> 6), (it >> 2) & 15, it & 3); }
    else if ((it -= 512) < 256) { ssd_sample_item(shm, P, l, it >> 1, it & 1); }
    else if ((it -= 256) < 128) { ret_sample_item(shm, P, l, it); }
    else { it -= 128; att_sample_item(shm, P, l, it); }
    __syncthreads();
    if (threadIdx.x == 0) s_item = small ? nxt : (int)atomicAdd(ctr, 1u);
    __syncthreads();
    it0 = s_item;
  }
}

#define SEQ0 0x87543210ull
#define LEN0 8
#define SEQ1 0x8754321ull
#define LEN1 7
constexpr int PH_G0 = 3;
constexpr int N_PHASES = PH_G0 + 2 * (LEN0 + LEN1) + 1;
#ifndef MAXPH
#define MAXPH N_PHASES
#endif
__global__ void __launch_bounds__(NT) fwd_kernel(Params P) {
  extern __shared__ __attribute__((aligned(16))) unsigned char lds[];
  char* shm = (char*)lds;
  cg::grid_group grid = cg::this_grid();
  unsigned char* ws = P.ws;
  const float* mod = (const float*)(ws + WS_MOD);
  for (int ph = P.ph_lo; ph < P.ph_hi; ++ph) {
    if (ph > P.ph_lo) grid.sync();
    if (ph == 0) { prep_phase(shm, P); continue; }
    if (ph == N_PHASES - 1) { final_norm_phase(P); continue; }
    const int q = (ph < PH_G0) ? 0 : ph - PH_G0, hf = q / (LEN0 + LEN1), qq = q % (LEN0 + LEN1), l = (qq >= LEN0) ? 1 : 0;
    const int sub = (ph == 1) ? 9 : (ph == 2) ? 10 : l ? (int)((SEQ1 >> (4 * (qq - LEN0))) & 15ull) : (int)((SEQ0 >> (4 * qq)) & 15ull);
    const int ntm = hf ? 65 : 64, RB = hf * HALF_ROWS, NV = hf ? 16512 : 16384;
    if (sub == 0) { norm_phase(P, l, hf, 0, l == 0); continue; }
    if (sub == 2) { conv_phase(P, l, hf); continue; }
    if (sub == 3) { mixer_phase(shm, P, l, hf, ph); continue; }
    if (sub == 4) { mix_phase(P, l, hf); continue; }
    Epi E{};
    const int Gd = gridDim.x;
    const int bxr = (Gd % 8 == 0) ? (int)((blockIdx.x % 8) * (Gd / 8) + blockIdx.x / 8) : (int)blockIdx.x;
    const int cw = (bxr < 41) ? 0 : (bxr < 57) ? 1 : 2;
    const bool first_res = (sub == 5 && l == 0);
    E.kind = (sub == 9) ? 3 : (sub == 10) ? 6 : (sub == 1) ? 0 : (sub == 7) ? 1 : 2;
    E.c16 = (u16*)(ws + WS_Z); E.ldc = (sub == 1) ? ZS : (sub == 10) ? (cw == 0 ? ZS : DFF) : DFF;
    E.rb = RB; E.nv = NV; E.xout = P.out; E.mod = mod; E.goff = l * 6144 + ((sub == 5) ? 2048 : 5120);
    E.res_p = first_res ? P.x_prompt : (const float*)P.out;
    E.res_s = first_res ? P.x_sample : (const float*)(P.out + (size_t)MPROMPT * D);
    E.modout = (float*)(ws + WS_MOD); E.ada_b = P.ada_b; E.shb = (u16*)(ws + WS_SHB);
    E.cout = (float*)(ws + ((cw == 0) ? WS_C1 : WS_C2 + (size_t)(cw - 1) * 144 * DFF * 4));
    E.fuse = (sub == 5 || (sub == 8 && l == 0)) ? 1 : 0;
    E.fw = (sub == 5) ? P.n2 + l * D : P.n1 + D;
    E.fsc = (sub == 5) ? l * 6144 + 4096 : 6144 + 1024;
    E.fa = (u16*)(ws + ((sub == 5) ? WS_XBC : WS_H));
    E.fss = (float*)(ws + ((sub == 5) ? WS_SS2 : WS_SS1));
    E.cons = (sub == 7 || (sub == 1 && l == 1)) ? 1 : 0;
    E.css = (const float*)(ws + ((sub == 7) ? WS_SS2 : WS_SS1));
    E.cc = (const float*)(ws + ((sub == 7) ? WS_C2 + (size_t)l * 144 * DFF * 4 : WS_C1));
    E.ccld = (sub == 7) ? DFF : ZS;
    const bf16* A = (const bf16*)(ws + ((sub == 9) ? WS_SC : (sub == 10) ? WS_SHB + (size_t)cw * 256 * D * 2 : (sub == 8) ? WS_Z : (sub == 7) ? WS_XBC : WS_H));
    const size_t boff = (sub == 9) ? WS_AWT : (sub == 10) ? (cw == 0 ? WS_WIN + (size_t)ZS * D * 2 : WS_WUP + (size_t)(cw - 1) * DFF * D * 2)
                      : (sub == 1) ? WS_WIN + (size_t)l * ZS * D * 2 : (sub == 5) ? WS_WOUT + (size_t)l * D * D * 2
                      : (sub == 7) ? WS_WUP + (size_t)l * DFF * D * 2 : WS_WDN + (size_t)l * D * DFF * 2;
    const bf16* Bt = (const bf16*)(ws + boff);
    const int K = (sub == 8) ? DFF : D;
    const int tm = (sub == 9 || sub == 10) ? 1 : ntm;
    const int tn = (sub == 9) ? 48 : (sub == 10) ? (cw == 0 ? 41 : 16) : (sub == 1) ? 41 : (sub == 7) ? 16 : 4;
    const int toff = (sub == 10) ? (cw == 0 ? 0 : cw == 1 ? 41 : 57) : 0;
    asm volatile("" : "+s"(E.xout), "+s"(E.res_p), "+s"(E.res_s), "+s"(E.mod), "+s"(A), "+s"(Bt), "+s"(E.fa), "+s"(E.fss), "+s"(E.css), "+s"(E.cc), "+s"(E.cout));
    gemm_phase(shm, A, Bt, K, tm, tn, E, (hf == 1 && sub == 8 && l == 1) ? 1 : 0, toff);
  }
}

extern "C" void kernel_launch(void* const* d_in, const int* in_sizes, int n_in, void* d_out, int out_size, void* d_ws, size_t ws_size, hipStream_t stream) {
  static int grid = 0;
  if (grid == 0) {
    if (n_in != 26 || ws_size < WS_END) { fprintf(stderr, "kernel_launch: bad inputs n_in=%d ws=%zu need %zu\n", n_in, ws_size, (size_t)WS_END); grid = -1; return; }
    int dev = 0, cus = 0, per_cu = 0;
    (void)hipGetDevice(&dev);
    (void)hipDeviceGetAttribute(&cus, hipDeviceAttributeMultiprocessorCount, dev);
    if (hipFuncSetAttribute((const void*)fwd_kernel, hipFuncAttributeMaxDynamicSharedMemorySize, LDS_BYTES) != hipSuccess) { fprintf(stderr, "hipFuncSetAttribute failed\n"); grid = -1; return; }
    (void)hipOccupancyMaxActiveBlocksPerMultiprocessor(&per_cu, (const void*)fwd_kernel, NT, LDS_BYTES);
    if (per_cu < 1) { fprintf(stderr, "occupancy query returned %d\n", per_cu); per_cu = 1; }
    (void)hipGetLastError();
    grid = cus * per_cu;
  }
  if (grid < 0) return;
  (void)hipMemsetAsync((char*)d_ws + WS_CTR, 0, 256, stream);
  Params p{};
  const float** pp = (const float**)&p;
  _Pragma("unroll") for (int i = 0; i < 26; ++i) pp[i] = (const float*)d_in[i];
  p.out = (float*)d_out; p.ws = (unsigned char*)d_ws;
#if FUSED
  p.ph_lo = 0; p.ph_hi = MAXPH;
  void* args[] = {&p};
  hipError_t e = hipLaunchCooperativeKernel((const void*)fwd_kernel, dim3(grid), dim3(NT), args, LDS_BYTES, stream);
  if (e != hipSuccess) fprintf(stderr, "cooperative launch failed: %s (grid %d)\n", hipGetErrorString(e), grid);
#else
  for (int ph = 0; ph < MAXPH; ++ph) {
    p.ph_lo = ph; p.ph_hi = ph + 1;
    hipLaunchKernelGGL(fwd_kernel, dim3(grid), dim3(NT), LDS_BYTES, stream, p);
  }
#endif
}
```

Measured before the change: 5.342 ms.

## Permute weight columns for 16-byte epilogue stores, use bpermute shuffles, simplify work queue

Result: no change. 5.253 ms (-1.7%).

```diff
diff --git a/kernel.hip b/kernel.hip
--- a/kernel.hip
+++ b/kernel.hip
@@ -70,6 +70,8 @@
 DI float softplusf(float x) { return x > 20.f ? x : log1pf(expf(x)); }
 DI int otid() { int t = threadIdx.x; asm volatile("" : "+v"(t)); return t; }
 template <class T> DI T* optr(T* p) { asm volatile("" : "+s"(p)); return p; }
+DI float shx(float v, int m, int lane) { return __int_as_float(__builtin_amdgcn_ds_bpermute((lane ^ m) << 2, __float_as_int(v))); }
+DI float shup(float v, int o, int lane) { return __int_as_float(__builtin_amdgcn_ds_bpermute((lane - o) << 2, __float_as_int(v))); }
 DI int modrow(int r) { return r < MPROMPT ? (r >> 11) : 16 + (r - MPROMPT); }
 DI void sincos_rev(float ang, float& s, float& c) {
   float k = rintf(ang * 0.15915494309189535f);
@@ -102,11 +104,12 @@
 #define LAS __attribute__((address_space(3)))
 constexpr int HTB = HALFT * BK * 2;
 DI void epilogue(const f32x4 (&acc)[2][2][4][2], const Epi& E, int brow, int bcol, int wr, int wc, int fr, int fq, int at) {
-  const int col0 = bcol + wc * 32 + fq * 4;
+  const int col0 = bcol + wc * 32 + fq * 8;
   const int row0 = brow + wr * 64 + fr;
+  const int lane = (fq << 4) | fr;
   const bool ptile = (E.rb + brow + 255) < MPROMPT;
   const int pb = (E.rb + brow) >> 11;
-#define ECOL(j) (col0 + ((j) >> 1) * HALFT + ((j) & 1) * 16)
+#define ECOL(j) (col0 + ((j) >> 1) * HALFT + ((j) & 1) * 4)
 #define EROW(g) (row0 + ((g) >> 2) * HALFT + ((g) & 3) * 16)
 #define EACC(g, j) acc[(g) >> 2][(j) >> 1][(g) & 3][(j) & 1]
   if (E.kind <= 1) {
@@ -123,11 +126,15 @@
         if (!ptile) { const int mrc = min(modrow(E.rb + row), 143);
           _Pragma("unroll") for (int j = 0; j < 4; ++j) cv[j] = *reinterpret_cast<const f32x4*>(E.cc + (size_t)mrc * E.ccld + ECOL(j)); }
       }
-      _Pragma("unroll") for (int j = 0; j < 4; ++j) {
-        f32x4 v = EACC(g, j);
-        if (E.cons) v = v * rsv + cv[j];
-        if (E.kind == 1) { _Pragma("unroll") for (int q = 0; q < 4; ++q) { const float a = fmaxf(v[q], 0.f); v[q] = a * a; } }
-        st4bf(E.c16 + (size_t)row * E.ldc + ECOL(j), v[0], v[1], v[2], v[3]);
+      _Pragma("unroll") for (int jb = 0; jb < 2; ++jb) {
+        float o[8];
+        _Pragma("unroll") for (int n = 0; n < 2; ++n) {
+          f32x4 v = EACC(g, 2 * jb + n);
+          if (E.cons) v = v * rsv + cv[2 * jb + n];
+          if (E.kind == 1) { _Pragma("unroll") for (int q = 0; q < 4; ++q) { const float a = fmaxf(v[q], 0.f); v[q] = a * a; } }
+          _Pragma("unroll") for (int q = 0; q < 4; ++q) o[4 * n + q] = v[q];
+        }
+        st8(E.c16 + (size_t)row * E.ldc + ECOL(2 * jb), pack8(o));
       }
     }
   } else if (E.kind == 2) {
@@ -172,7 +179,7 @@
           }
         }
         if (E.fuse) {
-          ssq += __shfl_xor(ssq, 16); ssq += __shfl_xor(ssq, 32);
+          ssq += shx(ssq, 16, lane); ssq += shx(ssq, 32, lane);
           if (fq == 0 && ok) unsafeAtomicAdd(E.fss + row, ssq);
         }
         _Pragma("unroll") for (int j = 0; j < 4; ++j) xc[j] = xq[j];
@@ -205,6 +212,7 @@
 #undef EACC
 }
 
+DI int perm32(int rho) { const int n = rho >> 4, i = rho & 15; return 8 * (i >> 2) + 4 * n + (i & 3); }
 DI void tile_of(int tile, int ntm, int ntn, int& pm, int& pn) {
   const int nig = 8 * ntn, gid = tile / nig, fm = gid * 8, gsz = min(ntm - fm, 8);
   pm = fm + ((tile % nig) % gsz); pn = (tile % nig) / gsz;
@@ -224,8 +232,10 @@
   const int aoff = lds_byte(wr * 64 + fr, fq * 8), boff = lds_byte(wc * 32 + fr, fq * 8);
 #define PSA(b, h) (((b) * 2 + (h)) * HTB)
 #define PSB(b, h) ((4 + (b) * 2 + (h)) * HTB)
-#define PSTAGE(bufoff, gbase) do { _Pragma("unroll") for (int _i = 0; _i < 2; ++_i) \
-    __builtin_amdgcn_global_load_lds((const unsigned*)((const char*)(gbase) + voffA[_i]), (LAS unsigned*)(lds + (bufoff) + ldsw + _i * 8192), 16, 0, 0); } while (0)
+#define PSTAGE(bufoff, gbase) PSTAGEX(bufoff, gbase, voffA)
+#define PSTAGEB(bufoff, gbase) PSTAGEX(bufoff, gbase, voffA)
+#define PSTAGEX(bufoff, gbase, VO) do { _Pragma("unroll") for (int _i = 0; _i < 2; ++_i) \
+    __builtin_amdgcn_global_load_lds((const unsigned*)((const char*)(gbase) + VO[_i]), (LAS unsigned*)(lds + (bufoff) + ldsw + _i * 8192), 16, 0, 0); } while (0)
 #define PLDA(dst, b, h) do { _Pragma("unroll") for (int m = 0; m < 4; ++m) _Pragma("unroll") for (int k = 0; k < 2; ++k) dst[m][k] = *(const LAS bf16x8*)(lds + PSA(b, h) + aoff + m * 2048 + k * 1024); } while (0)
 #define PLDB(dst, b, h) do { _Pragma("unroll") for (int n = 0; n < 2; ++n) _Pragma("unroll") for (int k = 0; k < 2; ++k) dst[n][k] = *(const LAS bf16x8*)(lds + PSB(b, h) + boff + n * 2048 + k * 1024); } while (0)
 #define PMMA(ai, bj, At, Bq) do { __builtin_amdgcn_s_setprio(1); _Pragma("unroll") for (int m = 0; m < 4; ++m) _Pragma("unroll") for (int n = 0; n < 2; ++n) _Pragma("unroll") for (int k = 0; k < 2; ++k) \
@@ -243,10 +253,10 @@
   _Pragma("unroll") for (int a = 0; a < 2; ++a) _Pragma("unroll") for (int b = 0; b < 2; ++b) _Pragma("unroll") for (int m = 0; m < 4; ++m) _Pragma("unroll") for (int n = 0; n < 2; ++n) acc[a][b][m][n] = (f32x4){0.f, 0.f, 0.f, 0.f};
   bf16x8 At[4][2], B0[2][2], B1[2][2];
   const char* cA = (const char*)Ag + (size_t)pm * tstep + (size_t)k0 * 2; const char* cB = (const char*)Btg + (size_t)pn * tstep + (size_t)k0 * 2;
-  PSTAGE(PSB(0, 0), cB); PSTAGE(PSA(0, 0), cA); PSTAGE(PSB(0, 1), cB + hstep); PSTAGE(PSA(0, 1), cA + hstep);
+  PSTAGEB(PSB(0, 0), cB); PSTAGE(PSA(0, 0), cA); PSTAGEB(PSB(0, 1), cB + hstep); PSTAGE(PSA(0, 1), cA + hstep);
   if (wr == 1) BAR;
   WAIT_V(4); BAR;
-  PSTAGE(PSB(1, 0), cB + kstep); PSTAGE(PSA(1, 0), cA + kstep); PSTAGE(PSB(1, 1), cB + hstep + kstep);
+  PSTAGEB(PSB(1, 0), cB + kstep); PSTAGE(PSA(1, 0), cA + kstep); PSTAGEB(PSB(1, 1), cB + hstep + kstep);
   WAIT_V(6); BAR;
   for (;;) {
     const int ntile = tile + G;
@@ -260,19 +270,19 @@
       const char* a3 = a2 + kstep; const char* b3 = b2 + kstep;
       PLDB(B0, 0, 0); SCHED; PLDA(At, 0, 0); PSTAGE(PSA(1, 1), a1 + hstep);
       WAIT_L(8); BAR; WAIT_L(0); PMMA(0, 0, At, B0); BAR; SCHED;
-      PLDB(B1, 0, 1); PSTAGE(PSB(0, 0), b2);
+      PLDB(B1, 0, 1); PSTAGEB(PSB(0, 0), b2);
       BAR; WAIT_L(0); PMMA(0, 1, At, B1); BAR;
       PLDA(At, 0, 1); PSTAGE(PSA(0, 0), a2);
       BAR; WAIT_L(0); PMMA(1, 0, At, B0); BAR; SCHED;
-      PSTAGE(PSB(0, 1), b2 + hstep);
+      PSTAGEB(PSB(0, 1), b2 + hstep);
       WAIT_V(6); BAR; PMMA(1, 1, At, B1); BAR;
       PLDB(B0, 1, 0); SCHED; PLDA(At, 1, 0); PSTAGE(PSA(0, 1), a2 + hstep);
       WAIT_L(8); BAR; WAIT_L(0); PMMA(0, 0, At, B0); BAR; SCHED;
-      PLDB(B1, 1, 1); PSTAGE(PSB(1, 0), b3);
+      PLDB(B1, 1, 1); PSTAGEB(PSB(1, 0), b3);
       BAR; WAIT_L(0); PMMA(0, 1, At, B1); BAR;
       PLDA(At, 1, 1); PSTAGE(PSA(1, 0), a3);
       BAR; WAIT_L(0); PMMA(1, 0, At, B0); BAR; SCHED;
-      PSTAGE(PSB(1, 1), b3 + hstep);
+      PSTAGEB(PSB(1, 1), b3 + hstep);
       WAIT_V(6); BAR; PMMA(1, 1, At, B1); BAR;
     }
     epilogue(acc, E, pm * BM, pn * BM, wr, wc, fr, fq, at);
@@ -319,7 +329,8 @@
       __syncthreads();
       { const TJob Jc = tjob_of(P, ws, job);
         const int nn = tid >> 3, kp = tid & 7; float o[8]; _Pragma("unroll") for (int j = 0; j < 8; ++j) o[j] = tl[(kp * 8 + j) * 65 + nn];
-        st8(Jc.dst + (size_t)(Jc.tn * 64 + nn) * Jc.K + Jc.tk * 64 + kp * 8, pack8(o)); }
+        const int ncol = Jc.tn * 64 + nn, c5 = ncol & 31, slot = (ncol & ~31) + 16 * ((c5 >> 2) & 1) + 4 * (c5 >> 3) + (c5 & 3);
+        st8(Jc.dst + (size_t)slot * Jc.K + Jc.tk * 64 + kp * 8, pack8(o)); }
     }
   }
   { unsigned* shb = (unsigned*)(ws + WS_SHB); _Pragma("unroll 1") for (int e = bx * NT + tid; e < 3 * 256 * 1024 / 2; e += G * NT) shb[e] = 0u; }
@@ -361,7 +372,7 @@
     f32x4 x[4], csh[4], csc[4]; float ss = 0.f;
     _Pragma("unroll") for (int k = 0; k < 4; ++k) { x[k] = nx[k]; csh[k] = nsh[k]; csc[k] = nsc[k]; ss += x[k][0] * x[k][0] + x[k][1] * x[k][1] + x[k][2] * x[k][2] + x[k][3] * x[k][3]; }
     if (lr + stride < NV) NORM_LOAD(lr + stride);
-    for (int o = 32; o >= 1; o >>= 1) ss += __shfl_xor(ss, o);
+    for (int o = 32; o >= 1; o >>= 1) ss += shx(ss, o, lane);
     const float rs = rsqrtf(ss * (1.f / D) + EPS);
     if (from_input && r >= MPROMPT) { _Pragma("unroll") for (int k = 0; k < 4; ++k) *reinterpret_cast<f32x4*>(P.out + (size_t)r * D + lane * 4 + 256 * k) = x[k]; }
     _Pragma("unroll") for (int k = 0; k < 4; ++k) {
@@ -384,7 +395,7 @@
     f32x4 x[4]; float ss = 0.f;
     _Pragma("unroll") for (int k = 0; k < 4; ++k) { x[k] = nx[k]; ss += x[k][0] * x[k][0] + x[k][1] * x[k][1] + x[k][2] * x[k][2] + x[k][3] * x[k][3]; }
     if (r + stride < MVALID) { _Pragma("unroll") for (int k = 0; k < 4; ++k) nx[k] = *reinterpret_cast<const f32x4*>(P.out + (size_t)(r + stride) * D + lane * 4 + 256 * k); }
-    for (int o = 32; o >= 1; o >>= 1) ss += __shfl_xor(ss, o);
+    for (int o = 32; o >= 1; o >>= 1) ss += shx(ss, o, lane);
     const float rs = rsqrtf(ss * (1.f / D) + EPS);
     _Pragma("unroll") for (int k = 0; k < 4; ++k) { const int c = lane * 4 + 256 * k; *reinterpret_cast<f32x4*>(xr + c) = x[k] * rs * fw4[k]; }
   }
@@ -460,8 +471,8 @@
     _Pragma("unroll") for (int k = 0; k < 2; ++k) {
       float ob[8], yg[8], so = 0.f, sy = 0.f;
       _Pragma("unroll") for (int j = 0; j < 8; ++j) { float o = bfs(vob[k][j]); ob[j] = o; so += o * o; float t = bfs(vy[k][j]) * siluf(bfs(vcz[k][j])); yg[j] = t; sy += t * t; }
-      so += __shfl_xor(so, 1); so += __shfl_xor(so, 2); so += __shfl_xor(so, 4); so += __shfl_xor(so, 8);
-      for (int o = 32; o >= 1; o >>= 1) sy += __shfl_xor(sy, o);
+      so += shx(so, 1, lane); so += shx(so, 2, lane); so += shx(so, 4, lane); so += shx(so, 8, lane);
+      for (int o = 32; o >= 1; o >>= 1) sy += shx(sy, o, lane);
       const float ro = rsqrtf(so * (1.f / 128.f) + EPS), ry = rsqrtf(sy * (1.f / 512.f) + EPS);
       float m[8];
       const f32x4 s0 = snv[k][0], s1 = snv[k][1];
@@ -519,11 +530,11 @@
       if (kt == qt) { _Pragma("unroll") for (int i = 0; i < 16; ++i) S[i] = (crow(i, h) > r) ? S[i] : -INFINITY; }
       if (kt == qt + 4) { _Pragma("unroll") for (int i = 0; i < 16; ++i) S[i] = (crow(i, h) <= r) ? S[i] : -INFINITY; }
       _Pragma("unroll") for (int i = 0; i < 16; ++i) mloc = fmaxf(mloc, S[i]);
-      mloc = fmaxf(mloc, __shfl_xor(mloc, 32));
+      mloc = fmaxf(mloc, shx(mloc, 32, lane));
       const float mnew = fmaxf(m, mloc), alpha = __builtin_amdgcn_exp2f(m - mnew);
       float ps = 0.f;
       _Pragma("unroll") for (int i = 0; i < 16; ++i) { const float p = __builtin_amdgcn_exp2f(S[i] - mnew); S[i] = p; ps += p; }
-      ps += __shfl_xor(ps, 32);
+      ps += shx(ps, 32, lane);
       lsum = lsum * alpha + ps; m = mnew;
       _Pragma("unroll") for (int i = 0; i < 16; ++i) { O0[i] *= alpha; O1[i] *= alpha; }
       const bf16x8 p0 = packP<0>(S), p1 = packP<1>(S);
@@ -666,7 +677,7 @@
     if (tid < 128) {
       const float dt = pdt;
       float v = dt * Aneg;
-      for (int o = 1; o < 64; o <<= 1) { const float t = __shfl_up(v, o); if (lane >= o) v += t; }
+      for (int o = 1; o < 64; o <<= 1) { const float t = shup(v, o, lane); if (lane >= o) v += t; }
       dtv[tid] = dt; acum[tid] = v;
       if (tid == 63) tot[0] = v;
     }
@@ -762,7 +773,7 @@
       const f32x4 hn = hv[k] * dA + Bv * (dt * xv);
       __builtin_nontemporal_store(hn, reinterpret_cast<f32x4*>(hout + p * 128 + n4));
       float y = hn[0] * Cv[0] + hn[1] * Cv[1] + hn[2] * Cv[2] + hn[3] * Cv[3];
-      for (int o = 16; o >= 1; o >>= 1) y += __shfl_xor(y, o);
+      for (int o = 16; o >= 1; o >>= 1) y += shx(y, o, lane);
       if ((lane & 31) == 0) YC[hc * 64 + p] = f2bf(y + dsk * xv);
     }
   }
@@ -801,7 +812,7 @@
       o4 += sn * qk[w * 128 + d];
     }
   }
-  _Pragma("unroll") for (int j = 0; j < 4; ++j) o4[j] += __shfl_xor(o4[j], 32);
+  _Pragma("unroll") for (int j = 0; j < 4; ++j) o4[j] += shx(o4[j], 32, lane);
   if (dsub == 0) st4bf(zr + C_BV + w * 128 + e4, o4[0], o4[1], o4[2], o4[3]);
 }
 
@@ -838,14 +849,14 @@
     _Pragma("unroll 1") for (int d = 0; d < 64; ++d) dot += qv[g * 64 + d] * Kc[c * 65 + d];
     const float score = dot * 0.125f + bt[(128 - c) * 16 + qh];
     float mx = score;
-    for (int o = 32; o >= 1; o >>= 1) mx = fmaxf(mx, __shfl_xor(mx, o));
+    for (int o = 32; o >= 1; o >>= 1) mx = fmaxf(mx, shx(mx, o, lane));
     if (lane == 0) red[w] = mx;
     __syncthreads();
     const float sink = P.sinks[l * 16 + qh];
     const float m = fmaxf(fmaxf(red[2 * g], red[2 * g + 1]), sink);
     const float e = __expf(score - m);
     float sm = e;
-    for (int o = 32; o >= 1; o >>= 1) sm += __shfl_xor(sm, o);
+    for (int o = 32; o >= 1; o >>= 1) sm += shx(sm, o, lane);
     if (lane == 0) red[8 + w] = sm;
     __syncthreads();
     const float den = red[8 + 2 * g] + red[8 + 2 * g + 1] + __expf(sink - m);
@@ -863,25 +874,18 @@
   __shared__ int s_item;
   unsigned* ctr = (unsigned*)(optr(P.ws) + WS_CTR) + ph;
   const int nitems = 128 + 64 + 512 + (hf ? 512 : 0);
-  __syncthreads();
-  if (threadIdx.x == 0) s_item = (int)atomicAdd(ctr, 1u);
-  __syncthreads();
-  int it0 = s_item;
-  while (it0 < nitems) {
-    const bool small = it0 >= 192;
-    int nxt = 0;
-    if (small && threadIdx.x == 0) nxt = (int)atomicAdd(ctr, 1u);
-    int it = it0;
+  for (;;) {
+    __syncthreads();
+    if (threadIdx.x == 0) s_item = (int)atomicAdd(ctr, 1u);
+    __syncthreads();
+    int it = s_item;
+    if (it >= nitems) break;
     if (it < 128) { ssd_prompt_item(shm, P, l, hf, hf * 8 + (it >> 4), it & 15); }
     else if ((it -= 128) < 64) { ret_prompt_item(shm, P, l, hf, hf * 8 + (it >> 3), it & 7); }
     else if ((it -= 64) < 512) { att_prompt_item(shm, P, l, hf, hf * 8 + (it >> 6), (it >> 2) & 15, it & 3); }
     else if ((it -= 512) < 256) { ssd_sample_item(shm, P, l, it >> 1, it & 1); }
     else if ((it -= 256) < 128) { ret_sample_item(shm, P, l, it); }
     else { it -= 128; att_sample_item(shm, P, l, it); }
-    __syncthreads();
-    if (threadIdx.x == 0) s_item = small ? nxt : (int)atomicAdd(ctr, 1u);
-    __syncthreads();
-    it0 = s_item;
   }
 }
 
```
